# Optimization experiments

Measured on AMD Instinct MI355X. Metric: run time of the kernel, lower is better.

The kernel has to match this reference:

```python
"""Two layers of a hybrid decoder trunk with parallel head groups (Hymba-style).

Each layer:
  h = h + W_o concat[ A(xn), B(xn), C(xn) ],  xn = RMSNorm(h)
     A: chunked causal spatial-gating MLP (gMLP SGU, 128-position chunks, 4 heads x 128)
     B: short gated convolution  B * conv3(C * x)      (4 channel groups x 128)
     C: gated DeltaNet, short conv on q/k/v, per-head decay, chunked (8 heads x 128)
  h = h + W2 relu(W1 RMSNorm(h))^2                   (squared-ReLU MLP, 4*D)
  h = h + (p[i] W_pp) * sigmoid(RMSNorm(h) W_pg)     (per-layer input embedding)
final RMSNorm.

Inputs: x (BATCH, SEQ, D_MODEL), p (DEPTH, BATCH, SEQ, 256), per-layer weights stacked on a
leading DEPTH axis. Output: (BATCH, SEQ, D_MODEL).
"""
import math
import jax, jax.numpy as jnp
from jax import lax
import numpy as np

D_MODEL = 2048
BATCH = 4
SEQ = 4096
DEPTH = 2

PLE_DIM = 256
SG_HEADS = 4
SG_HEAD_DIM = 128
SG_WIDTH = SG_HEADS * SG_HEAD_DIM
SG_CHUNK = 128
SC_GROUPS = 4
SC_GROUP_DIM = 128
SC_WIDTH = SC_GROUPS * SC_GROUP_DIM
SC_KERNEL = 3
GDN_HEADS = 8
GDN_HEAD_DIM = 128
GDN_WIDTH = GDN_HEADS * GDN_HEAD_DIM
GDN_CONV = 4
GDN_CHUNK = 64

MIX_WIDTH = SG_WIDTH + SC_WIDTH + GDN_WIDTH
D_FF = 4 * D_MODEL
EPS = 1e-6

IN_SIZES = (2 * SG_WIDTH, 3 * SC_WIDTH, 3 * GDN_WIDTH, GDN_WIDTH, GDN_HEADS, GDN_HEADS)
IN_COLS = int(sum(IN_SIZES))
IN_SPLITS = [int(s) for s in np.cumsum(IN_SIZES)[:-1]]


def rmsnorm(x, g):
    x32 = x.astype(jnp.float32)
    y = x32 * lax.rsqrt(jnp.mean(x32 * x32, axis=-1, keepdims=True) + EPS)
    return (y * g).astype(x.dtype)


def group_rmsnorm(x, g, n_groups):
    shp = x.shape
    xg = x.reshape(shp[:-1] + (n_groups, shp[-1] // n_groups))
    y = rmsnorm(xg, g.reshape(n_groups, shp[-1] // n_groups))
    return y.reshape(shp)


def layernorm(x, g, b):
    x32 = x.astype(jnp.float32)
    mu = jnp.mean(x32, axis=-1, keepdims=True)
    var = jnp.mean(jnp.square(x32 - mu), axis=-1, keepdims=True)
    return ((x32 - mu) * lax.rsqrt(var + EPS) * g + b).astype(x.dtype)


def causal_dwconv(x, w):
    K = w.shape[0]
    S = x.shape[1]
    xp = jnp.pad(x, ((0, 0), (K - 1, 0), (0, 0)))
    y = xp[:, 0:S] * w[0]
    for j in range(1, K):
        y = y + xp[:, j:j + S] * w[j]
    return y


def spatial_gating(u, v, ln_g, ln_b, w_s, b_s):
    Bsz, S, _ = v.shape
    nc = S // SG_CHUNK
    vh = v.reshape(Bsz, nc, SG_CHUNK, SG_HEADS, SG_HEAD_DIM)
    vh = layernorm(vh, ln_g.reshape(SG_HEADS, SG_HEAD_DIM), ln_b.reshape(SG_HEADS, SG_HEAD_DIM))
    w_causal = jnp.tril(w_s)
    f = jnp.einsum('hts,bnshd->bnthd', w_causal, vh) + jnp.transpose(b_s)[None, None, :, :, None]
    return u * f.reshape(Bsz, S, SG_WIDTH)


def gated_delta_chunked(q, k, v, g, beta):
    """Gated delta rule S_t = a_t S_{t-1} (I - b_t k_t k_t^T) + b_t k_t v_t^T, o_t = S_t^T q_t.
    q, k: (B, S, H, Dk) l2-normalised; v: (B, S, H, Dv); g: (B, S, H) log decay; beta: (B, S, H).
    Computed in float32 with WY chunks of GDN_CHUNK. Returns (B, S, H, Dv)."""
    Bsz, S, H, Dk = q.shape
    Dv = v.shape[-1]
    L = GDN_CHUNK
    nc = S // L

    def chunk4(t):
        return t.reshape(Bsz, nc, L, H, t.shape[-1]).transpose(0, 3, 1, 2, 4)

    def chunk3(t):
        return t.reshape(Bsz, nc, L, H).transpose(0, 3, 1, 2)

    q = chunk4(q.astype(jnp.float32)) * (Dk ** -0.5)
    k = chunk4(k.astype(jnp.float32))
    v = chunk4(v.astype(jnp.float32))
    gc = jnp.cumsum(chunk3(g.astype(jnp.float32)), axis=-1)
    beta = chunk3(beta.astype(jnp.float32))

    incl = jnp.tril(jnp.ones((L, L), dtype=bool))
    strict = jnp.tril(jnp.ones((L, L), dtype=bool), -1)
    diff = gc[..., :, None] - gc[..., None, :]
    decay_incl = jnp.where(incl, jnp.exp(jnp.where(incl, diff, 0.0)), 0.0)
    decay_strict = jnp.where(strict, decay_incl, 0.0)

    kb = k * beta[..., None]
    vb = v * beta[..., None]
    A = jnp.einsum('bhnid,bhnjd->bhnij', kb, k) * decay_strict
    eye = jnp.eye(L, dtype=jnp.float32)
    rhs = jnp.concatenate([vb, kb * jnp.exp(gc)[..., None]], axis=-1)
    sol = lax.linalg.triangular_solve(A + eye, rhs, left_side=True, lower=True,
                                      transpose_a=False, conjugate_a=False, unit_diagonal=True)
    value, kcd = sol[..., :Dv], sol[..., Dv:]

    intra = jnp.einsum('bhnid,bhnjd->bhnij', q, k) * decay_incl
    q_exp = q * jnp.exp(gc)[..., None]
    k_tail = k * jnp.exp(gc[..., -1:] - gc)[..., None]
    g_last = jnp.exp(gc[..., -1])

    def step(state, inp):
        qe, kc, val, intra_c, kt, gl = inp
        v_new = val - jnp.einsum('bhld,bhdv->bhlv', kc, state)
        o = jnp.einsum('bhld,bhdv->bhlv', qe, state) + jnp.einsum('bhij,bhjv->bhiv', intra_c, v_new)
        state = state * gl[..., None, None] + jnp.einsum('bhld,bhlv->bhdv', kt, v_new)
        return state, o

    xs = (jnp.moveaxis(q_exp, 2, 0), jnp.moveaxis(kcd, 2, 0), jnp.moveaxis(value, 2, 0),
          jnp.moveaxis(intra, 2, 0), jnp.moveaxis(k_tail, 2, 0), jnp.moveaxis(g_last, 2, 0))
    s0 = jnp.zeros((Bsz, H, Dk, Dv), jnp.float32)
    _, o = lax.scan(step, s0, xs)
    return o.transpose(1, 0, 3, 2, 4).reshape(Bsz, S, H, Dv)


def l2norm(x):
    x32 = x.astype(jnp.float32)
    return x32 * lax.rsqrt(jnp.sum(x32 * x32, axis=-1, keepdims=True) + EPS)


def hybrid_layer(h, p_i, norm_mix, w_in, sg_ln_g, sg_ln_b, sg_w, sg_b, sc_conv, gdn_conv,
                 gdn_a_log, gdn_dt_bias, gdn_norm, out_norm_a, out_norm_b, w_o, norm_ffn,
                 w_ff1, w_ff2, norm_ple, w_ple_gate, w_ple_proj):
    Bsz, S, _ = h.shape
    xn = rmsnorm(h, norm_mix)
    proj = xn @ w_in
    sg_uv, sc_bcx, gdn_qkv, gdn_z, gdn_a, gdn_b = jnp.split(proj, IN_SPLITS, axis=-1)

    u, v = jnp.split(jax.nn.gelu(sg_uv), 2, axis=-1)
    ya = spatial_gating(u, v, sg_ln_g, sg_ln_b, sg_w, sg_b)
    ya = group_rmsnorm(ya, out_norm_a, SG_HEADS)

    gb, gc_, xin = jnp.split(sc_bcx, 3, axis=-1)
    yb = gb * causal_dwconv(gc_ * xin, sc_conv)
    yb = group_rmsnorm(yb, out_norm_b, SC_GROUPS)

    qkv = jax.nn.silu(causal_dwconv(gdn_qkv, gdn_conv))
    q, k, vv = jnp.split(qkv, 3, axis=-1)
    q = l2norm(q.reshape(Bsz, S, GDN_HEADS, GDN_HEAD_DIM))
    k = l2norm(k.reshape(Bsz, S, GDN_HEADS, GDN_HEAD_DIM))
    vv = vv.reshape(Bsz, S, GDN_HEADS, GDN_HEAD_DIM)
    g = -jnp.exp(gdn_a_log.astype(jnp.float32)) * jax.nn.softplus(
        gdn_a.astype(jnp.float32) + gdn_dt_bias.astype(jnp.float32))
    beta = jax.nn.sigmoid(gdn_b.astype(jnp.float32))
    o = gated_delta_chunked(q, k, vv, g, beta)
    z = gdn_z.reshape(Bsz, S, GDN_HEADS, GDN_HEAD_DIM).astype(jnp.float32)
    yc = (rmsnorm(o, gdn_norm) * jax.nn.silu(z)).reshape(Bsz, S, GDN_WIDTH).astype(h.dtype)

    h = h + jnp.concatenate([ya, yb, yc], axis=-1) @ w_o

    hn = rmsnorm(h, norm_ffn)
    h = h + jnp.square(jax.nn.relu(hn @ w_ff1)) @ w_ff2

    hn = rmsnorm(h, norm_ple)
    h = h + (p_i @ w_ple_proj) * jax.nn.sigmoid(hn @ w_ple_gate)
    return h


def setup_inputs(seed: int = 0) -> dict:
    key = jax.random.key(seed)
    ks = jax.random.split(key, 24)

    def nrm(k, shape, scale):
        return jax.random.normal(k, shape, jnp.float32) * scale

    def gain(k, w):
        return 1.0 + nrm(k, (DEPTH, w), 0.02)

    dt = jnp.exp(jax.random.uniform(ks[11], (DEPTH, GDN_HEADS), jnp.float32,
                                    math.log(1e-3), math.log(1e-1)))
    return {
        "x": nrm(ks[0], (BATCH, SEQ, D_MODEL), 1.0),
        "p": nrm(ks[1], (DEPTH, BATCH, SEQ, PLE_DIM), 1.0),
        "norm_mix": gain(ks[2], D_MODEL),
        "w_in": nrm(ks[3], (DEPTH, D_MODEL, IN_COLS), D_MODEL ** -0.5),
        "sg_ln_g": gain(ks[4], SG_WIDTH),
        "sg_ln_b": nrm(ks[5], (DEPTH, SG_WIDTH), 0.02),
        "sg_w": nrm(ks[6], (DEPTH, SG_HEADS, SG_CHUNK, SG_CHUNK), 0.5 * SG_CHUNK ** -0.5),
        "sg_b": 1.0 + nrm(ks[7], (DEPTH, SG_HEADS, SG_CHUNK), 0.1),
        "sc_conv": nrm(ks[8], (DEPTH, SC_KERNEL, SC_WIDTH), SC_KERNEL ** -0.5),
        "gdn_conv": nrm(ks[9], (DEPTH, GDN_CONV, 3 * GDN_WIDTH), GDN_CONV ** -0.5),
        "gdn_a_log": jnp.log(jax.random.uniform(ks[10], (DEPTH, GDN_HEADS), jnp.float32, 1.0, 16.0)),
        "gdn_dt_bias": dt + jnp.log(-jnp.expm1(-dt)),
        "gdn_norm": gain(ks[12], GDN_HEAD_DIM),
        "out_norm_a": gain(ks[13], SG_WIDTH),
        "out_norm_b": gain(ks[14], SC_WIDTH),
        "w_o": nrm(ks[15], (DEPTH, MIX_WIDTH, D_MODEL), MIX_WIDTH ** -0.5),
        "norm_ffn": gain(ks[16], D_MODEL),
        "w_ff1": nrm(ks[17], (DEPTH, D_MODEL, D_FF), D_MODEL ** -0.5),
        "w_ff2": nrm(ks[18], (DEPTH, D_FF, D_MODEL), D_FF ** -0.5),
        "norm_ple": gain(ks[19], D_MODEL),
        "w_ple_gate": nrm(ks[20], (DEPTH, D_MODEL, D_MODEL), D_MODEL ** -0.5),
        "w_ple_proj": nrm(ks[21], (DEPTH, PLE_DIM, D_MODEL), PLE_DIM ** -0.5),
        "norm_final": 1.0 + nrm(ks[22], (D_MODEL,), 0.02),
    }


def reference(x, p, norm_mix, w_in, sg_ln_g, sg_ln_b, sg_w, sg_b, sc_conv, gdn_conv,
              gdn_a_log, gdn_dt_bias, gdn_norm, out_norm_a, out_norm_b, w_o, norm_ffn,
              w_ff1, w_ff2, norm_ple, w_ple_gate, w_ple_proj, norm_final):
    h = x
    for i in range(DEPTH):
        h = hybrid_layer(h, p[i], norm_mix[i], w_in[i], sg_ln_g[i], sg_ln_b[i], sg_w[i], sg_b[i],
                         sc_conv[i], gdn_conv[i], gdn_a_log[i], gdn_dt_bias[i], gdn_norm[i],
                         out_norm_a[i], out_norm_b[i], w_o[i], norm_ffn[i], w_ff1[i], w_ff2[i],
                         norm_ple[i], w_ple_gate[i], w_ple_proj[i])
    return rmsnorm(h, norm_final)
```

## Files before the change

### kernel.hip

```cpp
#include <hip/hip_runtime.h>
#include <hip/hip_cooperative_groups.h>
#include <cstdio>
#include <cstdint>
#include <cstddef>
namespace cg = cooperative_groups;

#ifndef MK_COOP
#define MK_COOP 1
#endif

#define LAS __attribute__((address_space(3)))
typedef unsigned short bf16_t;
typedef short bf16x8 __attribute__((ext_vector_type(8)));
typedef float f32x4 __attribute__((ext_vector_type(4)));
typedef float f32x2 __attribute__((ext_vector_type(2)));
typedef unsigned u32x4 __attribute__((ext_vector_type(4)));
typedef unsigned u32x2 __attribute__((ext_vector_type(2)));

namespace pg8 {
constexpr int BM = 256, BK = 64, HALF = 128, HTB = HALF * BK * 2, STAGE_BYTES = 8 * HTB, NXCD = 8, WGM = 8;
__host__ __device__ __forceinline__ int lds_byte(int r, int c) { const int st = (r >> 4) * 2 + (c >> 5), rr = r & 15, cc = c & 31, ob = rr * 64 + cc * 2; return st * 1024 + (ob ^ (((ob >> 9) & 1) << 5)); }
__host__ __device__ __forceinline__ void stage_rc(int b, int& R, int& C) { const int st = b / 1024, sb = b % 1024, swz = sb ^ (((sb >> 9) & 1) << 5); R = (st >> 1) * 16 + swz / 64; C = (st & 1) * 32 + (swz % 64) / 2; }
__host__ __device__ __forceinline__ int perm32(int rho) { const int n = rho >> 4, i = rho & 15; return 8 * (i >> 2) + 4 * n + (i & 3); }

struct Unit { int pm, pn; };
struct Gemm { const bf16_t* A; const bf16_t* Bt; int M, N, K; };

struct StaticOrder {
    int nM, nN, nwg, G, c;
    __host__ __device__ void init(int M, int N, int G_, int c_) { nM = M / BM; nN = N / BM; nwg = nM * nN; G = G_; c = c_; }
    __host__ __device__ bool next(int i, Unit& u) const {
        const long L = (long)i * G + c; if (L >= nwg) return false;
        int wgid = (int)L; { const int q = nwg / NXCD, r = nwg % NXCD, xcd = wgid % NXCD, off = wgid / NXCD; wgid = (xcd < r ? xcd * (q + 1) : r * (q + 1) + (xcd - r) * q) + off; }
        const int nig = WGM * nN, gid = wgid / nig, fm = gid * WGM, gsz = (nM - fm) < WGM ? (nM - fm) : WGM;
        u.pm = fm + ((wgid % nig) % gsz); u.pn = (wgid % nig) / gsz; return true;
    }
};

__device__ __forceinline__ unsigned cvt_pk_bf16(float lo, float hi) { unsigned r; asm volatile("v_cvt_pk_bf16_f32 %0, %1, %2" : "=v"(r) : "v"(lo), "v"(hi)); return r; }

template <class Epi>
__device__ __forceinline__ void gemm_phase(LAS unsigned char* lds, const Gemm g, const StaticOrder& S, const Epi& E, const int tid) {
    const int wid = __builtin_amdgcn_readfirstlane(tid >> 6), lane = tid & 63, wr = wid >> 2, wc = wid & 3, fr = lane & 15, fq = lane >> 4;
    int K_ = g.K; asm volatile("" : "+s"(K_)); const int K = K_, nt = K / BK;
    unsigned voffA[2], voffB[2];
#pragma unroll
    for (int i = 0; i < 2; ++i) { int R, C; stage_rc(tid * 16 + i * 8192, R, C); const int Rb = (R & ~31) + perm32(R & 31);
        voffA[i] = (unsigned)(R * K + C) * 2u; voffB[i] = (unsigned)(Rb * K + C) * 2u; }
    const size_t kstep = (size_t)(BK * 2);
    const size_t hstep = (size_t)HALF * K * 2;
    const size_t tstep = 2 * hstep;
    const unsigned ldsw = (unsigned)wid * 1024u;
    const int aoff = lds_byte(wr * 64 + fr, fq * 8), boff = lds_byte(wc * 32 + fr, fq * 8);
#define PG8_SA(b, h) (((b) * 2 + (h)) * HTB)
#define PG8_SB(b, h) ((4 + (b) * 2 + (h)) * HTB)
#define PG8_STAGE(bufoff, gbase, voff) do { _Pragma("unroll") for (int _i = 0; _i < 2; ++_i) \
        __builtin_amdgcn_global_load_lds((const unsigned*)((const char*)(gbase) + (voff)[_i]), (LAS unsigned*)(lds + (bufoff) + ldsw + _i * 8192), 16, 0, 0); } while (0)
#define PG8_LDA(dst, b, h) do { _Pragma("unroll") for (int m = 0; m < 4; ++m) _Pragma("unroll") for (int k = 0; k < 2; ++k) dst[m][k] = *(const LAS bf16x8*)(lds + PG8_SA(b, h) + aoff + m * 2048 + k * 1024); } while (0)
#define PG8_LDB(dst, b, h) do { _Pragma("unroll") for (int n = 0; n < 2; ++n) _Pragma("unroll") for (int k = 0; k < 2; ++k) dst[n][k] = *(const LAS bf16x8*)(lds + PG8_SB(b, h) + boff + n * 2048 + k * 1024); } while (0)
#define PG8_MMA(ai, bj, At, Bt) do { __builtin_amdgcn_s_setprio(1); _Pragma("unroll") for (int m = 0; m < 4; ++m) _Pragma("unroll") for (int n = 0; n < 2; ++n) _Pragma("unroll") for (int k = 0; k < 2; ++k) \
        acc[ai][bj][m][n] = __builtin_amdgcn_mfma_f32_16x16x32_bf16(Bt[n][k], At[m][k], acc[ai][bj][m][n], 0, 0, 0); __builtin_amdgcn_s_setprio(0); } while (0)
#define PG8_WAIT_V(n) asm volatile("s_waitcnt vmcnt(" #n ")" ::: "memory")
#define PG8_WAIT_L(n) asm volatile("s_waitcnt lgkmcnt(" #n ")" ::: "memory")
#define PG8_BAR __builtin_amdgcn_s_barrier()
#define PG8_SCHED __builtin_amdgcn_sched_barrier(0)
    Unit cur, nxt; int ui = 0;
    if (!S.next(0, cur)) return;
    f32x4 acc[2][2][4][2];
#pragma unroll
    for (int a = 0; a < 2; ++a)
#pragma unroll
        for (int b = 0; b < 2; ++b)
#pragma unroll
            for (int m = 0; m < 4; ++m)
#pragma unroll
                for (int n = 0; n < 2; ++n) acc[a][b][m][n] = (f32x4){0.f, 0.f, 0.f, 0.f};
    bf16x8 At[4][2], B0[2][2], B1[2][2];
    const char* cA = (const char*)g.A + (size_t)cur.pm * tstep; const char* cB = (const char*)g.Bt + (size_t)cur.pn * tstep;
    PG8_STAGE(PG8_SB(0, 0), cB, voffB); PG8_STAGE(PG8_SB(0, 1), cB + hstep, voffB); PG8_STAGE(PG8_SA(0, 0), cA, voffA); PG8_STAGE(PG8_SA(0, 1), cA + hstep, voffA);
    if (wr == 1) PG8_BAR;
    PG8_WAIT_V(2); PG8_BAR;
    PG8_STAGE(PG8_SB(1, 0), cB + kstep, voffB); PG8_STAGE(PG8_SA(1, 0), cA + kstep, voffA); PG8_STAGE(PG8_SB(1, 1), cB + hstep + kstep, voffB);
    PG8_WAIT_V(6); PG8_BAR;
    for (;;) {
        const bool has_next = S.next(ui + 1, nxt);
        const char* nA = has_next ? (const char*)g.A + (size_t)nxt.pm * tstep : cA; const char* nB = has_next ? (const char*)g.Bt + (size_t)nxt.pn * tstep : cB;
        for (int t = 0; t < nt; t += 2) {
            const bool last = (t == nt - 2);
            const char* a1 = cA + (size_t)(t + 1) * kstep;
            const char* a2 = last ? nA : cA + (size_t)(t + 2) * kstep; const char* b2 = last ? nB : cB + (size_t)(t + 2) * kstep;
            const char* a3 = a2 + kstep; const char* b3 = b2 + kstep;
            PG8_LDB(B0, 0, 0); PG8_LDB(B1, 0, 1); PG8_SCHED; PG8_LDA(At, 0, 0); PG8_STAGE(PG8_SA(1, 1), a1 + hstep, voffA);
            PG8_WAIT_V(8); PG8_WAIT_L(0); PG8_BAR; PG8_MMA(0, 0, At, B0); PG8_MMA(0, 1, At, B1); PG8_BAR; PG8_SCHED;
            PG8_LDA(At, 0, 1); PG8_STAGE(PG8_SB(0, 0), b2, voffB); PG8_STAGE(PG8_SB(0, 1), b2 + hstep, voffB); PG8_STAGE(PG8_SA(0, 0), a2, voffA);
            PG8_WAIT_V(8); PG8_WAIT_L(0); PG8_BAR; PG8_MMA(1, 0, At, B0); PG8_MMA(1, 1, At, B1); PG8_BAR; PG8_SCHED;
            PG8_LDB(B0, 1, 0); PG8_LDB(B1, 1, 1); PG8_SCHED; PG8_LDA(At, 1, 0); PG8_STAGE(PG8_SA(0, 1), a2 + hstep, voffA);
            PG8_WAIT_V(8); PG8_WAIT_L(0); PG8_BAR; PG8_MMA(0, 0, At, B0); PG8_MMA(0, 1, At, B1); PG8_BAR; PG8_SCHED;
            PG8_LDA(At, 1, 1); PG8_STAGE(PG8_SB(1, 0), b3, voffB); PG8_STAGE(PG8_SB(1, 1), b3 + hstep, voffB); PG8_STAGE(PG8_SA(1, 0), a3, voffA);
            PG8_WAIT_V(8); PG8_WAIT_L(0); PG8_BAR; PG8_MMA(1, 0, At, B0); PG8_MMA(1, 1, At, B1); PG8_BAR; PG8_SCHED;
        }
        if (wr == 0) PG8_BAR;
        E(acc, cur, wr, wc, fr, fq);
        if (!has_next) break;
#pragma unroll
        for (int a = 0; a < 2; ++a)
#pragma unroll
            for (int b = 0; b < 2; ++b)
#pragma unroll
                for (int m = 0; m < 4; ++m)
#pragma unroll
                    for (int n = 0; n < 2; ++n) acc[a][b][m][n] = (f32x4){0.f, 0.f, 0.f, 0.f};
        cur = nxt; cA = nA; cB = nB; ++ui;
        if (wr == 1) PG8_BAR;
    }
    PG8_WAIT_V(0);
    PG8_BAR;
#undef PG8_SA
#undef PG8_SB
#undef PG8_STAGE
#undef PG8_LDA
#undef PG8_LDB
#undef PG8_MMA
#undef PG8_WAIT_V
#undef PG8_WAIT_L
#undef PG8_BAR
#undef PG8_SCHED
}
}

constexpr int TOK = 16384, DM = 2048, SEQL = 4096, FFD = 8192, PLE = 256;
constexpr int INC = 6672, INP = 6912, PJ = 6656;
constexpr int C_U = 0, C_V = 512, C_GB = 1024, C_GC = 1536, C_XI = 2048, C_Q = 2560, C_Z = 5632;
constexpr float EPSF = 1e-6f;
constexpr int NTHREADS = 512, NWAVES = 8;
constexpr int LDS_BYTES = 147456;

constexpr size_t WS_AB = 0;
constexpr size_t WS_GL = 1048576;
constexpr size_t WS_WIN = 2097152;
constexpr size_t WS_WO = WS_WIN + (size_t)INP * DM * 2;
constexpr size_t WS_W1 = WS_WO + (size_t)DM * DM * 2;
constexpr size_t WS_W2 = WS_W1 + (size_t)FFD * DM * 2;
constexpr size_t WS_WG = WS_W2 + (size_t)FFD * DM * 2;
constexpr size_t WS_WP = WS_WG + (size_t)DM * DM * 2;
constexpr size_t WS_P16 = WS_WP + (size_t)DM * PLE * 2;
constexpr size_t WS_XN = WS_P16 + (size_t)TOK * PLE * 2;
constexpr size_t WS_BIG = WS_XN + (size_t)TOK * DM * 2;
constexpr size_t WS_GDN = WS_BIG + (size_t)TOK * FFD * 2;
constexpr size_t GDN_ITEM = 73728;
constexpr size_t WS_END = WS_GDN + 2048 * GDN_ITEM;

struct Args {
    const float *x, *p, *norm_mix, *w_in, *sg_ln_g, *sg_ln_b, *sg_w, *sg_b, *sc_conv, *gdn_conv, *gdn_a_log, *gdn_dt_bias, *gdn_norm,
        *out_norm_a, *out_norm_b, *w_o, *norm_ffn, *w_ff1, *w_ff2, *norm_ple, *w_ple_gate, *w_ple_proj, *norm_final;
    float* out; unsigned char* ws; int ph_lo, ph_hi, coop, pad;
};

__device__ __forceinline__ unsigned pk2(float lo, float hi) { return pg8::cvt_pk_bf16(lo, hi); }
__device__ __forceinline__ float bf2f(unsigned short v) { return __uint_as_float((unsigned)v << 16); }
__device__ __forceinline__ float bflo(unsigned w) { return __uint_as_float(w << 16); }
__device__ __forceinline__ float bfhi(unsigned w) { return __uint_as_float(w & 0xffff0000u); }
__device__ __forceinline__ float wave_sum(float v) {
#pragma unroll
    for (int o = 1; o < 64; o <<= 1) v += __shfl_xor(v, o);
    return v;
}
__device__ __forceinline__ float sigmoidf_(float x) { return 1.0f / (1.0f + __expf(-x)); }
__device__ __forceinline__ float gelu_tanh(float x) { const float y = 1.5957691216057308f * x * (1.0f + 0.044715f * x * x); return x / (1.0f + __expf(-y)); }
__device__ __forceinline__ bf16x8 pack8(const f32x4 a, const f32x4 b) {
    u32x4 w; w.x = pk2(a[0], a[1]); w.y = pk2(a[2], a[3]); w.z = pk2(b[0], b[1]); w.w = pk2(b[2], b[3]);
    return __builtin_bit_cast(bf16x8, w);
}
__host__ __device__ __forceinline__ int kperm(int d) { return (d & ~31) + 8 * ((d >> 2) & 3) + 4 * ((d >> 4) & 1) + (d & 3); }
#define LDS_WAIT() asm volatile("s_waitcnt lgkmcnt(0)" ::: "memory")

#define EPI_LOOP_BEGIN  _Pragma("unroll") for (int ai = 0; ai < 2; ++ai) _Pragma("unroll") for (int m = 0; m < 4; ++m) { const int row = u.pm * 256 + ai * 128 + wr * 64 + m * 16 + fr; \
                        _Pragma("unroll") for (int bj = 0; bj < 2; ++bj) { const int col = u.pn * 256 + bj * 128 + wc * 32 + 8 * fq; f32x4 v0 = acc[ai][bj][m][0], v1 = acc[ai][bj][m][1];
#define EPI_LOOP_END    } }
#define EPI_ARGS const f32x4 (&acc)[2][2][4][2], const pg8::Unit& u, int wr, int wc, int fr, int fq

struct EpiProj {
    bf16_t* P; float* AB;
    __device__ __forceinline__ void operator()(EPI_ARGS) const {
        if (u.pn < 26) {
            const bool act = u.pn < 4;
            EPI_LOOP_BEGIN
                if (act) {
#pragma unroll
                    for (int e = 0; e < 4; ++e) { v0[e] = gelu_tanh(v0[e]); v1[e] = gelu_tanh(v1[e]); }
                }
                u32x4 w; w.x = pk2(v0[0], v0[1]); w.y = pk2(v0[2], v0[3]); w.z = pk2(v1[0], v1[1]); w.w = pk2(v1[2], v1[3]);
                *(u32x4*)(P + (size_t)row * PJ + col) = w;
            EPI_LOOP_END
        } else {
            if (wc == 0 && fq < 2) {
#pragma unroll
                for (int ai = 0; ai < 2; ++ai)
#pragma unroll
                    for (int m = 0; m < 4; ++m) { const int row = u.pm * 256 + ai * 128 + wr * 64 + m * 16 + fr;
                        *(f32x4*)(AB + (size_t)row * 16 + 8 * fq) = acc[ai][0][m][0]; *(f32x4*)(AB + (size_t)row * 16 + 8 * fq + 4) = acc[ai][0][m][1]; }
            }
        }
    }
};
struct EpiRes {
    const float* base; float* out;
    __device__ __forceinline__ void operator()(EPI_ARGS) const {
        EPI_LOOP_BEGIN
            const size_t off = (size_t)row * DM + col;
            const f32x4 b0 = *(const f32x4*)(base + off), b1 = *(const f32x4*)(base + off + 4);
            *(f32x4*)(out + off) = b0 + v0; *(f32x4*)(out + off + 4) = b1 + v1;
        EPI_LOOP_END
    }
};
struct EpiRelu2 {
    bf16_t* O;
    __device__ __forceinline__ void operator()(EPI_ARGS) const {
        EPI_LOOP_BEGIN
#pragma unroll
            for (int e = 0; e < 4; ++e) { const float a = fmaxf(v0[e], 0.f), b = fmaxf(v1[e], 0.f); v0[e] = a * a; v1[e] = b * b; }
            u32x4 w; w.x = pk2(v0[0], v0[1]); w.y = pk2(v0[2], v0[3]); w.z = pk2(v1[0], v1[1]); w.w = pk2(v1[2], v1[3]);
            *(u32x4*)(O + (size_t)row * FFD + col) = w;
        EPI_LOOP_END
    }
};
struct EpiPlain {
    bf16_t* O;
    __device__ __forceinline__ void operator()(EPI_ARGS) const {
        EPI_LOOP_BEGIN
            u32x4 w; w.x = pk2(v0[0], v0[1]); w.y = pk2(v0[2], v0[3]); w.z = pk2(v1[0], v1[1]); w.w = pk2(v1[2], v1[3]);
            *(u32x4*)(O + (size_t)row * DM + col) = w;
        EPI_LOOP_END
    }
};
struct EpiGate {
    const bf16_t* PP; float* out;
    __device__ __forceinline__ void operator()(EPI_ARGS) const {
        EPI_LOOP_BEGIN
            const size_t off = (size_t)row * DM + col;
            const u32x4 pw = *(const u32x4*)(PP + off);
            const f32x4 b0 = *(const f32x4*)(out + off), b1 = *(const f32x4*)(out + off + 4);
            f32x4 o0, o1;
            o0[0] = b0[0] + bflo(pw.x) * sigmoidf_(v0[0]); o0[1] = b0[1] + bfhi(pw.x) * sigmoidf_(v0[1]);
            o0[2] = b0[2] + bflo(pw.y) * sigmoidf_(v0[2]); o0[3] = b0[3] + bfhi(pw.y) * sigmoidf_(v0[3]);
            o1[0] = b1[0] + bflo(pw.z) * sigmoidf_(v1[0]); o1[1] = b1[1] + bfhi(pw.z) * sigmoidf_(v1[1]);
            o1[2] = b1[2] + bflo(pw.w) * sigmoidf_(v1[2]); o1[3] = b1[3] + bfhi(pw.w) * sigmoidf_(v1[3]);
            *(f32x4*)(out + off) = o0; *(f32x4*)(out + off + 4) = o1;
        EPI_LOOP_END
    }
};

__device__ __forceinline__ void transpose_item(const float* W, int K, int N, int Npad, bf16_t* WT, LAS float* scr, int item, int lane) {
    const int nblk = Npad / 32, kb = item / nblk, nb = item % nblk, k0 = 64 * kb, n0 = 32 * nb;
    const int nn = n0 + (lane & 31); const bool ok = nn < N;
#pragma unroll 8
    for (int i = 0; i < 32; ++i) { const int kk = 2 * i + (lane >> 5); scr[kk * 33 + (lane & 31)] = ok ? W[(size_t)(k0 + kk) * N + nn] : 0.f; }
    LDS_WAIT(); asm volatile("" ::: "memory");
    const int c = lane & 7;
#pragma unroll
    for (int j = 0; j < 4; ++j) { const int n = (lane >> 3) + 8 * j; const LAS float* s = scr + (8 * c) * 33 + n;
        u32x4 o; o.x = pk2(s[0 * 33], s[1 * 33]); o.y = pk2(s[2 * 33], s[3 * 33]); o.z = pk2(s[4 * 33], s[5 * 33]); o.w = pk2(s[6 * 33], s[7 * 33]);
        *(u32x4*)(WT + (size_t)(n0 + n) * K + k0 + 8 * c) = o; }
    LDS_WAIT(); asm volatile("" ::: "memory");
}
__device__ __forceinline__ void rms_row_bf16(const float* xrow, const float* g, bf16_t* orow, int lane) {
    const f32x4* xr = (const f32x4*)xrow + lane; const f32x4* gr = (const f32x4*)g + lane;
    f32x4 v[8]; float s = 0.f;
#pragma unroll
    for (int j = 0; j < 8; ++j) { v[j] = xr[64 * j]; s += (v[j][0] * v[j][0] + v[j][1] * v[j][1]) + (v[j][2] * v[j][2] + v[j][3] * v[j][3]); }
    const float rstd = 1.0f / sqrtf(wave_sum(s) * (1.0f / DM) + EPSF);
    u32x2* o8 = (u32x2*)orow + lane;
#pragma unroll
    for (int j = 0; j < 8; ++j) { const f32x4 gg = gr[64 * j]; u32x2 w; w.x = pk2(v[j][0] * rstd * gg[0], v[j][1] * rstd * gg[1]); w.y = pk2(v[j][2] * rstd * gg[2], v[j][3] * rstd * gg[3]); o8[64 * j] = w; }
}
__device__ __forceinline__ void rms_row_f32(const float* xrow, const float* g, float* orow, int lane) {
    const f32x4* xr = (const f32x4*)xrow + lane; const f32x4* gr = (const f32x4*)g + lane;
    f32x4 v[8]; float s = 0.f;
#pragma unroll
    for (int j = 0; j < 8; ++j) { v[j] = xr[64 * j]; s += (v[j][0] * v[j][0] + v[j][1] * v[j][1]) + (v[j][2] * v[j][2] + v[j][3] * v[j][3]); }
    const float rstd = 1.0f / sqrtf(wave_sum(s) * (1.0f / DM) + EPSF);
    f32x4* o = (f32x4*)orow + lane;
#pragma unroll
    for (int j = 0; j < 8; ++j) { const f32x4 gg = gr[64 * j]; o[64 * j] = v[j] * rstd * gg; }
}

__device__ __forceinline__ void gdn_chunk_item(LAS unsigned char* L, int item, const bf16_t* P, const float* AB, const float* convw, const float* a_log, const float* dt_bias,
                                               unsigned char* GDN, float* GL, int tid) {
    const int n = item & 63, bh = item >> 6, h = bh & 7, b = bh >> 3;
    const int tok0 = b * SEQL + n * 64;
    const int wave = tid >> 6, lane = tid & 63, q4 = lane >> 4, c15 = lane & 15;
    LAS bf16_t* Kb = (LAS bf16_t*)(L);
    LAS bf16_t* Qb = (LAS bf16_t*)(L + 17408);
    LAS float* Af = (LAS float*)(L + 34816);
    LAS float* X = (LAS float*)(L + 51200);
    LAS float* gcs = (LAS float*)(L + 116736);
    LAS float* bts = gcs + 64;
    LAS float* egc = gcs + 128;
    unsigned char* gbase = GDN + (size_t)item * GDN_ITEM;
    bf16_t* g_qexp = (bf16_t*)gbase; bf16_t* g_kcd = (bf16_t*)(gbase + 16384); bf16_t* g_ktT = (bf16_t*)(gbase + 32768);
    bf16_t* g_valT = (bf16_t*)(gbase + 49152); bf16_t* g_intra = (bf16_t*)(gbase + 65536);

    if (wave == 0) {
        const float a = AB[(size_t)(tok0 + lane) * 16 + h], bb = AB[(size_t)(tok0 + lane) * 16 + 8 + h];
        const float xs = a + dt_bias[h];
        const float sp = xs > 20.f ? xs : log1pf(__expf(xs));
        float c = -__expf(a_log[h]) * sp;
#pragma unroll
        for (int o = 1; o < 64; o <<= 1) { const float t = __shfl_up(c, o); if (lane >= o) c += t; }
        gcs[lane] = c; bts[lane] = sigmoidf_(bb); egc[lane] = __expf(c);
    }
    __syncthreads();
    if (wave < 6) {
        const int cgi = tid % 48, seg = tid / 48, which = cgi >> 4, cc = (cgi & 15) * 8;
        const int col = C_Q + which * 1024 + h * 128 + cc;
        float w[4][8];
#pragma unroll
        for (int j = 0; j < 4; ++j) { const f32x4 a = *(const f32x4*)(convw + j * 3072 + which * 1024 + h * 128 + cc), bq = *(const f32x4*)(convw + j * 3072 + which * 1024 + h * 128 + cc + 4);
            w[j][0] = a[0]; w[j][1] = a[1]; w[j][2] = a[2]; w[j][3] = a[3]; w[j][4] = bq[0]; w[j][5] = bq[1]; w[j][6] = bq[2]; w[j][7] = bq[3]; }
        float x0[8], x1[8], x2[8], x3[8];
        auto ldrow = [&](int r, float (&dst)[8]) {
            if (n * 64 + r >= 0) { const u32x4 v = *(const u32x4*)(P + (size_t)(tok0 + r) * PJ + col);
                dst[0] = bflo(v.x); dst[1] = bfhi(v.x); dst[2] = bflo(v.y); dst[3] = bfhi(v.y); dst[4] = bflo(v.z); dst[5] = bfhi(v.z); dst[6] = bflo(v.w); dst[7] = bfhi(v.w); }
            else {
#pragma unroll
                for (int e = 0; e < 8; ++e) dst[e] = 0.f; }
        };
        ldrow(seg * 8 - 3, x0); ldrow(seg * 8 - 2, x1); ldrow(seg * 8 - 1, x2);
#pragma unroll
        for (int i = 0; i < 8; ++i) {
            const int t = seg * 8 + i;
            ldrow(t, x3);
            float y[8]; float ss = 0.f;
#pragma unroll
            for (int e = 0; e < 8; ++e) { const float c = w[0][e] * x0[e] + w[1][e] * x1[e] + w[2][e] * x2[e] + w[3][e] * x3[e]; y[e] = c * sigmoidf_(c); ss += y[e] * y[e]; }
            ss += __shfl_xor(ss, 1); ss += __shfl_xor(ss, 2); ss += __shfl_xor(ss, 4); ss += __shfl_xor(ss, 8);
            const float rn = 1.0f / sqrtf(ss + EPSF);
            const float bt = bts[t], eg = egc[t];
            if (which == 0) {
                const float s = rn * 0.08838834764831845f;
                u32x4 o; o.x = pk2(y[0] * s, y[1] * s); o.y = pk2(y[2] * s, y[3] * s); o.z = pk2(y[4] * s, y[5] * s); o.w = pk2(y[6] * s, y[7] * s);
                *(LAS u32x4*)(Qb + t * 136 + cc) = o;
            } else if (which == 1) {
                u32x4 o; o.x = pk2(y[0] * rn, y[1] * rn); o.y = pk2(y[2] * rn, y[3] * rn); o.z = pk2(y[4] * rn, y[5] * rn); o.w = pk2(y[6] * rn, y[7] * rn);
                *(LAS u32x4*)(Kb + t * 136 + cc) = o;
                const float s = rn * bt * eg;
                *(LAS f32x4*)(X + t * 256 + 128 + cc) = (f32x4){y[0] * s, y[1] * s, y[2] * s, y[3] * s};
                *(LAS f32x4*)(X + t * 256 + 128 + cc + 4) = (f32x4){y[4] * s, y[5] * s, y[6] * s, y[7] * s};
            } else {
                *(LAS f32x4*)(X + t * 256 + cc) = (f32x4){y[0] * bt, y[1] * bt, y[2] * bt, y[3] * bt};
                *(LAS f32x4*)(X + t * 256 + cc + 4) = (f32x4){y[4] * bt, y[5] * bt, y[6] * bt, y[7] * bt};
            }
#pragma unroll
            for (int e = 0; e < 8; ++e) { x0[e] = x1[e]; x1[e] = x2[e]; x2[e] = x3[e]; }
        }
    }
    __syncthreads();
    {
        const int ti = wave >> 1;
        bf16x8 ak[4], aq[4];
#pragma unroll
        for (int kb = 0; kb < 4; ++kb) { ak[kb] = *(const LAS bf16x8*)(Kb + (16 * ti + c15) * 136 + 32 * kb + 8 * q4); aq[kb] = *(const LAS bf16x8*)(Qb + (16 * ti + c15) * 136 + 32 * kb + 8 * q4); }
#pragma unroll
        for (int jj = 0; jj < 2; ++jj) {
            const int tj = 2 * (wave & 1) + jj;
            f32x4 dk = (f32x4){0.f, 0.f, 0.f, 0.f}, dq = (f32x4){0.f, 0.f, 0.f, 0.f};
#pragma unroll
            for (int kb = 0; kb < 4; ++kb) { const bf16x8 bk = *(const LAS bf16x8*)(Kb + (16 * tj + c15) * 136 + 32 * kb + 8 * q4);
                dk = __builtin_amdgcn_mfma_f32_16x16x32_bf16(ak[kb], bk, dk, 0, 0, 0); dq = __builtin_amdgcn_mfma_f32_16x16x32_bf16(aq[kb], bk, dq, 0, 0, 0); }
            const int j = 16 * tj + c15; const float gj = gcs[j];
#pragma unroll
            for (int r = 0; r < 4; ++r) { const int i = 16 * ti + 4 * q4 + r;
                const float dec = (j <= i) ? __expf(fminf(gcs[i] - gj, 0.f)) : 0.f;
                Af[i * 64 + j] = (j < i) ? bts[i] * dk[r] * dec : 0.f;
                g_intra[i * 64 + kperm(j)] = (bf16_t)(pk2(dq[r] * dec, 0.f) & 0xffffu); }
        }
    }
    __syncthreads();
    if (tid < 256) {
        const int c = tid;
        float x[64];
#pragma unroll
        for (int i = 0; i < 64; ++i) {
            float a = X[i * 256 + c];
#pragma unroll
            for (int j = 0; j < i; ++j) a -= Af[i * 64 + j] * x[j];
            x[i] = a;
        }
        if (c < 128) {
#pragma unroll
            for (int k = 0; k < 8; ++k) { u32x4 o; o.x = pk2(x[8 * k], x[8 * k + 1]); o.y = pk2(x[8 * k + 2], x[8 * k + 3]); o.z = pk2(x[8 * k + 4], x[8 * k + 5]); o.w = pk2(x[8 * k + 6], x[8 * k + 7]);
                *(u32x4*)(g_valT + c * 64 + 8 * k) = o; }
        } else {
            const int pd = kperm(c - 128);
#pragma unroll
            for (int i = 0; i < 64; ++i) g_kcd[i * 128 + pd] = (bf16_t)(pk2(x[i], 0.f) & 0xffffu);
        }
    } else {
        const int t2 = tid - 256;
        {
            const int l = t2 >> 2, kb = t2 & 3; const float eg = egc[l];
#pragma unroll
            for (int k4 = 0; k4 < 4; ++k4) { float v[8];
#pragma unroll
                for (int e = 0; e < 8; ++e) { const int pos = 8 * k4 + e, qq = pos >> 3, jh = (pos >> 2) & 1, r = pos & 3; v[e] = bf2f(Qb[l * 136 + 32 * kb + 16 * jh + 4 * qq + r]) * eg; }
                u32x4 o; o.x = pk2(v[0], v[1]); o.y = pk2(v[2], v[3]); o.z = pk2(v[4], v[5]); o.w = pk2(v[6], v[7]);
                *(u32x4*)(g_qexp + l * 128 + 32 * kb + 8 * k4) = o; }
        }
        {
            const int d = t2 >> 1, kb2 = t2 & 1; const float glast = gcs[63];
#pragma unroll
            for (int k4 = 0; k4 < 4; ++k4) { float v[8];
#pragma unroll
                for (int e = 0; e < 8; ++e) { const int pos = 8 * k4 + e, qq = pos >> 3, jh = (pos >> 2) & 1, r = pos & 3; const int l = 32 * kb2 + 16 * jh + 4 * qq + r; v[e] = bf2f(Kb[l * 136 + d]) * __expf(glast - gcs[l]); }
                u32x4 o; o.x = pk2(v[0], v[1]); o.y = pk2(v[2], v[3]); o.z = pk2(v[4], v[5]); o.w = pk2(v[6], v[7]);
                *(u32x4*)(g_ktT + d * 64 + 32 * kb2 + 8 * k4) = o; }
        }
        if (t2 == 0) GL[item] = egc[63];
    }
    __syncthreads();
}

__device__ __forceinline__ void gdn_scan(LAS unsigned char* L, int bh, const unsigned char* GDN, const float* GL, const bf16_t* P, const float* gnorm, bf16_t* MIX, int tid) {
    const int h = bh & 7, b = bh >> 3;
    const int wave = tid >> 6, lane = tid & 63, q4 = lane >> 4, c15 = lane & 15;
    LAS unsigned char* Lq = L;
    LAS unsigned char* Lk = L + 17408;
    LAS unsigned char* Lt = L + 34816;
    LAS unsigned char* Li = L + 53248;
    LAS float* Lo = (LAS float*)(L + 62464);
    f32x4 S[8];
#pragma unroll
    for (int T = 0; T < 8; ++T) S[T] = (f32x4){0.f, 0.f, 0.f, 0.f};
    u32x4 pf[7];
    const int c0 = tid, c1 = tid + 512;
#define SCAN_LOAD(nn) do { const unsigned char* gb_ = GDN + (size_t)(bh * 64 + (nn)) * GDN_ITEM; \
        pf[0] = *(const u32x4*)(gb_ + c0 * 16); pf[1] = *(const u32x4*)(gb_ + c1 * 16); \
        pf[2] = *(const u32x4*)(gb_ + 16384 + c0 * 16); pf[3] = *(const u32x4*)(gb_ + 16384 + c1 * 16); \
        pf[4] = *(const u32x4*)(gb_ + 32768 + c0 * 16); pf[5] = *(const u32x4*)(gb_ + 32768 + c1 * 16); \
        pf[6] = *(const u32x4*)(gb_ + 65536 + c0 * 16); } while (0)
#define SCAN_STORE() do { \
        *(LAS u32x4*)(Lq + (c0 >> 4) * 272 + (c0 & 15) * 16) = pf[0]; *(LAS u32x4*)(Lq + (c1 >> 4) * 272 + (c1 & 15) * 16) = pf[1]; \
        *(LAS u32x4*)(Lk + (c0 >> 4) * 272 + (c0 & 15) * 16) = pf[2]; *(LAS u32x4*)(Lk + (c1 >> 4) * 272 + (c1 & 15) * 16) = pf[3]; \
        *(LAS u32x4*)(Lt + (c0 >> 3) * 144 + (c0 & 7) * 16) = pf[4]; *(LAS u32x4*)(Lt + (c1 >> 3) * 144 + (c1 & 7) * 16) = pf[5]; \
        *(LAS u32x4*)(Li + (c0 >> 3) * 144 + (c0 & 7) * 16) = pf[6]; } while (0)
    SCAN_LOAD(0); SCAN_STORE();
    __syncthreads();
    for (int n = 0; n < 64; ++n) {
        if (n + 1 < 64) SCAN_LOAD(n + 1);
        const unsigned char* gb = GDN + (size_t)(bh * 64 + n) * GDN_ITEM;
        const float gl = GL[bh * 64 + n];
        u32x2 vraw[4];
#pragma unroll
        for (int t = 0; t < 4; ++t) vraw[t] = *(const u32x2*)(gb + 49152 + ((16 * wave + c15) * 64 + 16 * t + 4 * q4) * 2);
        bf16x8 Sp[4];
#pragma unroll
        for (int kb = 0; kb < 4; ++kb) Sp[kb] = pack8(S[2 * kb], S[2 * kb + 1]);
        f32x4 Vn[4];
#pragma unroll
        for (int t = 0; t < 4; ++t) {
            f32x4 pa = (f32x4){0.f, 0.f, 0.f, 0.f};
#pragma unroll
            for (int kb = 0; kb < 4; ++kb) { const bf16x8 a = *(const LAS bf16x8*)(Lk + (16 * t + c15) * 272 + (32 * kb + 8 * q4) * 2); pa = __builtin_amdgcn_mfma_f32_16x16x32_bf16(a, Sp[kb], pa, 0, 0, 0); }
            Vn[t] = (f32x4){bflo(vraw[t].x), bfhi(vraw[t].x), bflo(vraw[t].y), bfhi(vraw[t].y)} - pa;
        }
        bf16x8 Vp[2];
        Vp[0] = pack8(Vn[0], Vn[1]); Vp[1] = pack8(Vn[2], Vn[3]);
#pragma unroll
        for (int t = 0; t < 4; ++t) {
            f32x4 o = (f32x4){0.f, 0.f, 0.f, 0.f};
#pragma unroll
            for (int kb = 0; kb < 4; ++kb) { const bf16x8 a = *(const LAS bf16x8*)(Lq + (16 * t + c15) * 272 + (32 * kb + 8 * q4) * 2); o = __builtin_amdgcn_mfma_f32_16x16x32_bf16(a, Sp[kb], o, 0, 0, 0); }
#pragma unroll
            for (int kb = 0; kb < 2; ++kb) { const bf16x8 a = *(const LAS bf16x8*)(Li + (16 * t + c15) * 144 + (32 * kb + 8 * q4) * 2); o = __builtin_amdgcn_mfma_f32_16x16x32_bf16(a, Vp[kb], o, 0, 0, 0); }
#pragma unroll
            for (int r = 0; r < 4; ++r) Lo[(16 * t + 4 * q4 + r) * 132 + 16 * wave + c15] = o[r];
        }
#pragma unroll
        for (int T = 0; T < 8; ++T) {
            f32x4 s = S[T] * gl;
#pragma unroll
            for (int kb = 0; kb < 2; ++kb) { const bf16x8 a = *(const LAS bf16x8*)(Lt + (16 * T + c15) * 144 + (32 * kb + 8 * q4) * 2); s = __builtin_amdgcn_mfma_f32_16x16x32_bf16(a, Vp[kb], s, 0, 0, 0); }
            S[T] = s;
        }
        __syncthreads();
        {
            const int l = tid >> 3, part = tid & 7; const size_t tok = (size_t)b * SEQL + n * 64 + l;
            f32x4 ov[4]; float ss = 0.f;
#pragma unroll
            for (int k = 0; k < 4; ++k) { ov[k] = *(const LAS f32x4*)(Lo + l * 132 + part * 16 + 4 * k); ss += (ov[k][0] * ov[k][0] + ov[k][1] * ov[k][1]) + (ov[k][2] * ov[k][2] + ov[k][3] * ov[k][3]); }
            ss += __shfl_xor(ss, 1); ss += __shfl_xor(ss, 2); ss += __shfl_xor(ss, 4);
            const float rstd = 1.0f / sqrtf(ss * (1.0f / 128.f) + EPSF);
            const u32x4 z0 = *(const u32x4*)(P + tok * PJ + C_Z + h * 128 + part * 16), z1 = *(const u32x4*)(P + tok * PJ + C_Z + h * 128 + part * 16 + 8);
            float zz[16] = {bflo(z0.x), bfhi(z0.x), bflo(z0.y), bfhi(z0.y), bflo(z0.z), bfhi(z0.z), bflo(z0.w), bfhi(z0.w), bflo(z1.x), bfhi(z1.x), bflo(z1.y), bfhi(z1.y), bflo(z1.z), bfhi(z1.z), bflo(z1.w), bfhi(z1.w)};
            float res[16];
#pragma unroll
            for (int k = 0; k < 4; ++k) { const f32x4 gg = *(const f32x4*)(gnorm + part * 16 + 4 * k);
#pragma unroll
                for (int e = 0; e < 4; ++e) { const float z = zz[4 * k + e]; res[4 * k + e] = ov[k][e] * rstd * gg[e] * (z * sigmoidf_(z)); } }
            u32x4 w0, w1; w0.x = pk2(res[0], res[1]); w0.y = pk2(res[2], res[3]); w0.z = pk2(res[4], res[5]); w0.w = pk2(res[6], res[7]);
            w1.x = pk2(res[8], res[9]); w1.y = pk2(res[10], res[11]); w1.z = pk2(res[12], res[13]); w1.w = pk2(res[14], res[15]);
            *(u32x4*)(MIX + tok * DM + 1024 + h * 128 + part * 16) = w0; *(u32x4*)(MIX + tok * DM + 1024 + h * 128 + part * 16 + 8) = w1;
        }
        if (n + 1 < 64) SCAN_STORE();
        __syncthreads();
    }
#undef SCAN_LOAD
#undef SCAN_STORE
}

__device__ __forceinline__ void sgu_item(LAS unsigned char* L, int item, const bf16_t* P, const float* sgw, const float* sgb, const float* lng, const float* lnb, const float* ona, bf16_t* MIX, int tid) {
    const int h = item & 3, n = (item >> 2) & 31, b = item >> 7;
    const size_t tok0 = (size_t)b * SEQL + n * 128;
    const int wave = tid >> 6, lane = tid & 63, q4 = lane >> 4, c15 = lane & 15;
    LAS bf16_t* Wl = (LAS bf16_t*)L;
    LAS bf16_t* Vt = (LAS bf16_t*)(L + 34816);
    {
        const int t = tid >> 2, s0 = (tid & 3) * 32; const float* wr = sgw + (size_t)h * 16384 + t * 128 + s0;
#pragma unroll
        for (int k = 0; k < 4; ++k) { const f32x4 a = *(const f32x4*)(wr + 8 * k), c = *(const f32x4*)(wr + 8 * k + 4); float v[8] = {a[0], a[1], a[2], a[3], c[0], c[1], c[2], c[3]};
#pragma unroll
            for (int e = 0; e < 8; ++e) v[e] = (s0 + 8 * k + e <= t) ? v[e] : 0.f;
            u32x4 o; o.x = pk2(v[0], v[1]); o.y = pk2(v[2], v[3]); o.z = pk2(v[4], v[5]); o.w = pk2(v[6], v[7]);
            *(LAS u32x4*)(Wl + t * 136 + s0 + 8 * k) = o; }
    }
    {
        const int s = tid >> 2, d0 = (tid & 3) * 32; const bf16_t* vr = P + (tok0 + s) * PJ + C_V + h * 128 + d0;
        float v[32]; float sm = 0.f;
#pragma unroll
        for (int k = 0; k < 4; ++k) { const u32x4 w = *(const u32x4*)(vr + 8 * k); v[8 * k] = bflo(w.x); v[8 * k + 1] = bfhi(w.x); v[8 * k + 2] = bflo(w.y); v[8 * k + 3] = bfhi(w.y); v[8 * k + 4] = bflo(w.z); v[8 * k + 5] = bfhi(w.z); v[8 * k + 6] = bflo(w.w); v[8 * k + 7] = bfhi(w.w); }
#pragma unroll
        for (int e = 0; e < 32; ++e) sm += v[e];
        sm += __shfl_xor(sm, 1); sm += __shfl_xor(sm, 2);
        const float mu = sm * (1.0f / 128.f); float sq = 0.f;
#pragma unroll
        for (int e = 0; e < 32; ++e) { v[e] -= mu; sq += v[e] * v[e]; }
        sq += __shfl_xor(sq, 1); sq += __shfl_xor(sq, 2);
        const float rstd = 1.0f / sqrtf(sq * (1.0f / 128.f) + EPSF);
#pragma unroll
        for (int e = 0; e < 32; ++e) { const float y = v[e] * rstd * lng[h * 128 + d0 + e] + lnb[h * 128 + d0 + e]; Vt[(d0 + e) * 136 + s] = (bf16_t)(pk2(y, 0.f) & 0xffffu); }
    }
    __syncthreads();
    {
        f32x4 D[8];
#pragma unroll
        for (int tj = 0; tj < 8; ++tj) D[tj] = (f32x4){0.f, 0.f, 0.f, 0.f};
        const int nkb = (wave >> 1) + 1;
        for (int kb = 0; kb < nkb; ++kb) {
            const bf16x8 a = *(const LAS bf16x8*)(Wl + (16 * wave + c15) * 136 + 32 * kb + 8 * q4);
#pragma unroll
            for (int tj = 0; tj < 8; ++tj) { const bf16x8 bv = *(const LAS bf16x8*)(Vt + (16 * tj + c15) * 136 + 32 * kb + 8 * q4); D[tj] = __builtin_amdgcn_mfma_f32_16x16x32_bf16(a, bv, D[tj], 0, 0, 0); }
        }
        float ss[4] = {0.f, 0.f, 0.f, 0.f};
#pragma unroll
        for (int r = 0; r < 4; ++r) { const int t = 16 * wave + 4 * q4 + r; const float bias = sgb[h * 128 + t]; const bf16_t* ur = P + (tok0 + t) * PJ + C_U + h * 128 + c15;
#pragma unroll
            for (int tj = 0; tj < 8; ++tj) { const float uu = bf2f(ur[16 * tj]); const float y = uu * (D[tj][r] + bias); D[tj][r] = y; ss[r] += y * y; } }
#pragma unroll
        for (int r = 0; r < 4; ++r) { float s = ss[r]; s += __shfl_xor(s, 1); s += __shfl_xor(s, 2); s += __shfl_xor(s, 4); s += __shfl_xor(s, 8); ss[r] = 1.0f / sqrtf(s * (1.0f / 128.f) + EPSF); }
#pragma unroll
        for (int r = 0; r < 4; ++r) { const int t = 16 * wave + 4 * q4 + r; bf16_t* orow = MIX + (tok0 + t) * DM + h * 128 + c15;
#pragma unroll
            for (int tj = 0; tj < 8; ++tj) orow[16 * tj] = (bf16_t)(pk2(D[tj][r] * ss[r] * ona[h * 128 + 16 * tj + c15], 0.f) & 0xffffu); }
    }
    __syncthreads();
}

__device__ __forceinline__ void unpack8(const u32x4 w, float (&v)[8]) { v[0] = bflo(w.x); v[1] = bfhi(w.x); v[2] = bflo(w.y); v[3] = bfhi(w.y); v[4] = bflo(w.z); v[5] = bfhi(w.z); v[6] = bflo(w.w); v[7] = bfhi(w.w); }
__device__ __forceinline__ void shortconv_token(int tok, const bf16_t* P, const float* scw, const float* onb, bf16_t* MIX, int lane) {
    const int c = lane * 8, pos = tok & (SEQL - 1);
    const bf16_t* row = P + (size_t)tok * PJ;
    float gb[8], acc[8];
    unpack8(*(const u32x4*)(row + C_GB + c), gb);
#pragma unroll
    for (int e = 0; e < 8; ++e) acc[e] = 0.f;
#pragma unroll
    for (int j = 0; j < 3; ++j) {
        const int back = 2 - j;
        if (pos - back >= 0) { float g[8], xi[8]; const bf16_t* r2 = row - (size_t)back * PJ;
            unpack8(*(const u32x4*)(r2 + C_GC + c), g); unpack8(*(const u32x4*)(r2 + C_XI + c), xi);
            const f32x4 w0 = *(const f32x4*)(scw + j * 512 + c), w1 = *(const f32x4*)(scw + j * 512 + c + 4);
#pragma unroll
            for (int e = 0; e < 4; ++e) { acc[e] += w0[e] * (g[e] * xi[e]); acc[4 + e] += w1[e] * (g[4 + e] * xi[4 + e]); } }
    }
    float ss = 0.f;
#pragma unroll
    for (int e = 0; e < 8; ++e) { acc[e] *= gb[e]; ss += acc[e] * acc[e]; }
    ss += __shfl_xor(ss, 1); ss += __shfl_xor(ss, 2); ss += __shfl_xor(ss, 4); ss += __shfl_xor(ss, 8);
    const float rstd = 1.0f / sqrtf(ss * (1.0f / 128.f) + EPSF);
    const f32x4 g0 = *(const f32x4*)(onb + c), g1 = *(const f32x4*)(onb + c + 4);
    u32x4 o; o.x = pk2(acc[0] * rstd * g0[0], acc[1] * rstd * g0[1]); o.y = pk2(acc[2] * rstd * g0[2], acc[3] * rstd * g0[3]);
    o.z = pk2(acc[4] * rstd * g1[0], acc[5] * rstd * g1[1]); o.w = pk2(acc[6] * rstd * g1[2], acc[7] * rstd * g1[3]);
    *(u32x4*)(MIX + (size_t)tok * DM + 512 + c) = o;
}


#define XB_TMO      128
#define XB_XCNT(j)  (256  + 64 * (j))
#define XB_XSUB(j)  (1280 + 64 * (j))
#define XB_XGEN(j)  (2304 + 64 * (j))
#define XB_TOP      3328
#define XB_TOPGEN   3392
#define XCD_BAR_WORDS 3456
#define XB_SPIN_CAP (1u << 22)
__device__ __forceinline__ unsigned xb_ld(unsigned* p)              { return __hip_atomic_load(p, __ATOMIC_RELAXED, __HIP_MEMORY_SCOPE_AGENT); }
__device__ __forceinline__ unsigned xb_add(unsigned* p, unsigned v) { return __hip_atomic_fetch_add(p, v, __ATOMIC_RELAXED, __HIP_MEMORY_SCOPE_AGENT); }
__device__ __forceinline__ unsigned xb_xcc_id() { return (unsigned)__builtin_amdgcn_s_getreg((3 << 11) | 20) & 0xFu; }
#define XB_SPIN(cond, bar) do { unsigned _sp = 0; while (cond) { __builtin_amdgcn_s_sleep(1); \
    if ((++_sp & 255u) == 0u) { if (xb_ld(&(bar)[XB_TMO])) break; if (_sp > XB_SPIN_CAP) { atomicAdd(&(bar)[XB_TMO], 1u); break; } } } } while (0)
struct XcdBarrier { unsigned* bar; unsigned x; volatile LAS unsigned* st; };
__device__ __forceinline__ XcdBarrier xcd_barrier_post(unsigned* bar, volatile LAS unsigned* st) {
    XcdBarrier b; b.bar = bar; b.x = xb_xcc_id(); b.st = st;
    if (threadIdx.x == 0) (void)xb_add(&bar[XB_XCNT(b.x)], 1u);
    return b;
}
__device__ __forceinline__ void xcd_barrier_complete(unsigned* bar, unsigned x, unsigned& nloc, unsigned& nx) {
    const unsigned G = gridDim.x * gridDim.y * gridDim.z;
    unsigned sum, cnt, mine, sp = 0u;
    for (;;) {
        sum = 0u; cnt = 0u; mine = 0u;
#pragma unroll
        for (unsigned j = 0; j < 16; ++j) { const unsigned c = xb_ld(&bar[XB_XCNT(j)]); sum += c; cnt += (c > 0u) ? 1u : 0u; mine = (j == x) ? c : mine; }
        if (sum == G) break;
        __builtin_amdgcn_s_sleep(1);
        if ((++sp & 255u) == 0u) { if (xb_ld(&bar[XB_TMO])) break; if (sp > XB_SPIN_CAP) { atomicAdd(&bar[XB_TMO], 1u); break; } }
    }
    nloc = mine > 0u ? mine : 1u; nx = cnt > 0u ? cnt : 1u;
}
__device__ __forceinline__ void xcd_barrier(const XcdBarrier& b) {
    asm volatile("s_waitcnt vmcnt(0)" ::: "memory");
    __syncthreads();
    if (threadIdx.x == 0) {
        unsigned* bar = b.bar;
        __builtin_amdgcn_s_waitcnt(0);
        unsigned nloc = b.st[0], nx = b.st[1];
        if (nloc == 0u) { xcd_barrier_complete(bar, b.x, nloc, nx); b.st[0] = nloc; b.st[1] = nx; }
        const unsigned old = xb_add(&bar[XB_XSUB(b.x)], 1u);
        const unsigned gen = old / nloc;
        if (old + 1u == (gen + 1u) * nloc) {
            __builtin_amdgcn_fence(__ATOMIC_RELEASE, "agent");
            asm volatile("s_waitcnt vmcnt(0)" ::: "memory");
            const unsigned og = xb_add(&bar[XB_TOP], 1u);
            const unsigned tg = og / nx;
            if (og + 1u == (tg + 1u) * nx) xb_add(&bar[XB_TOPGEN], 1u);
            else XB_SPIN(xb_ld(&bar[XB_TOPGEN]) == tg, bar);
            __builtin_amdgcn_fence(__ATOMIC_ACQUIRE, "agent");
            xb_add(&bar[XB_XGEN(b.x)], 1u);
            asm volatile("s_waitcnt vmcnt(0)" ::: "memory");
        } else {
            XB_SPIN(xb_ld(&bar[XB_XGEN(b.x)]) == gen, bar);
            __builtin_amdgcn_fence(__ATOMIC_ACQUIRE, "agent");
            asm volatile("s_waitcnt vmcnt(0)" ::: "memory");
        }
    }
    __syncthreads();
}
constexpr size_t WS_BAR = 1048576 + 65536;
constexpr int LDS_MISC = 131072 + 320;

typedef const char __attribute__((address_space(4))) kchar_t;
#define KARG(field) (*(decltype(Args::field) const __attribute__((address_space(4)))*)(kp + offsetof(Args, field)))
#define PHASE_BEGIN int tid = threadIdx.x; asm volatile("" : "+v"(tid)); const int lane = tid & 63, wave = __builtin_amdgcn_readfirstlane(tid >> 6); \
    const int G = gridDim.x, bx = blockIdx.x, gw = bx * NWAVES + wave, NGW = G * NWAVES; (void)lane; (void)gw; (void)NGW; \
    kchar_t* kp = (kchar_t*)__builtin_amdgcn_kernarg_segment_ptr(); asm volatile("" : "+s"(kp)); \
    unsigned char* ws = KARG(ws); (void)ws; int l = lsel; asm volatile("" : "+s"(l));
#define WSP(T, off) ((T*)(ws + (off)))
__global__ void __launch_bounds__(NTHREADS, 2) hybrid_fwd(Args a) {
    extern __shared__ __attribute__((aligned(16))) unsigned char lds_raw[];
    LAS unsigned char* L = (LAS unsigned char*)lds_raw;
    const int lo = a.ph_lo, hi = a.ph_hi, coop = a.coop;
    if (threadIdx.x < 8) ((LAS unsigned*)(L + LDS_MISC))[threadIdx.x] = 0u;
    __syncthreads();
    XcdBarrier xbar; xbar.bar = (unsigned*)(a.ws + WS_BAR); xbar.x = 0; xbar.st = nullptr;
    if (coop) xbar = xcd_barrier_post((unsigned*)(a.ws + WS_BAR), (volatile LAS unsigned*)(L + LDS_MISC));
    bool first_seam = true;
#ifndef PH_MASK
#define PH_MASK 0xFFFFu
#endif
#define IN(k) (((PH_MASK >> ((k) >= 20 ? 10 : (k) % 10)) & 1u) && lo <= (k) && (k) < hi)
#ifndef PROBE_DUP
#define PROBE_DUP 0u
#endif
#define NREP(k) (1 + (int)((PROBE_DUP >> (k)) & 1u))
#ifndef PROBE_SYNC
#define PROBE_SYNC 1
#endif
#define SEAM() do { if (coop) { for (int s_ = 0; s_ < PROBE_SYNC; ++s_) { if (first_seam) { cg::this_grid().sync(); first_seam = false; } else xcd_barrier(xbar); } } else __syncthreads(); } while (0)

#pragma unroll 1
    for (int lsel = 0; lsel < 2; ++lsel) {
        const int pb = lsel * 10;
        if (IN(pb + 0)) for (int rep_ = 0; rep_ < NREP(0); ++rep_) { if (rep_) __syncthreads();
            PHASE_BEGIN
            LAS float* scr = (LAS float*)(L + wave * 16384);
            constexpr int I_IN = 32 * (INP / 32), I_O = 32 * 64, I_1 = 32 * 256, I_2 = 128 * 64, I_G = 32 * 64, I_P = 4 * 64;
            constexpr int NITEMS = I_IN + I_O + I_1 + I_2 + I_G + I_P;
            for (int it = gw; it < NITEMS; it += NGW) {
                int r = it;
                if (r < I_IN) { transpose_item(KARG(w_in) + (size_t)l * DM * INC, DM, INC, INP, WSP(bf16_t, WS_WIN), scr, r, lane); continue; } r -= I_IN;
                if (r < I_O) { transpose_item(KARG(w_o) + (size_t)l * DM * DM, DM, DM, DM, WSP(bf16_t, WS_WO), scr, r, lane); continue; } r -= I_O;
                if (r < I_1) { transpose_item(KARG(w_ff1) + (size_t)l * DM * FFD, DM, FFD, FFD, WSP(bf16_t, WS_W1), scr, r, lane); continue; } r -= I_1;
                if (r < I_2) { transpose_item(KARG(w_ff2) + (size_t)l * DM * FFD, FFD, DM, DM, WSP(bf16_t, WS_W2), scr, r, lane); continue; } r -= I_2;
                if (r < I_G) { transpose_item(KARG(w_ple_gate) + (size_t)l * DM * DM, DM, DM, DM, WSP(bf16_t, WS_WG), scr, r, lane); continue; } r -= I_G;
                transpose_item(KARG(w_ple_proj) + (size_t)l * PLE * DM, PLE, DM, DM, WSP(bf16_t, WS_WP), scr, r, lane);
            }
            {
                const f32x4* src = (const f32x4*)(KARG(p) + (size_t)l * TOK * PLE); u32x2* dst = WSP(u32x2, WS_P16);
                for (int i = bx * NTHREADS + tid; i < TOK * PLE / 4; i += G * NTHREADS) { const f32x4 v = src[i]; u32x2 w; w.x = pk2(v[0], v[1]); w.y = pk2(v[2], v[3]); dst[i] = w; }
            }
            const float* hsrc = (l == 0) ? KARG(x) : (const float*)KARG(out);
            for (int m = gw; m < TOK; m += NGW) rms_row_bf16(hsrc + (size_t)m * DM, KARG(norm_mix) + l * DM, WSP(bf16_t, WS_XN) + (size_t)m * DM, lane);
        }
        if (IN(pb + 0) && IN(pb + 1)) SEAM();
        if (IN(pb + 1)) for (int rep_ = 0; rep_ < NREP(1); ++rep_) { if (rep_) __syncthreads();
            PHASE_BEGIN
            pg8::Gemm g{WSP(bf16_t, WS_XN), WSP(bf16_t, WS_WIN), TOK, INP, DM}; pg8::StaticOrder S; S.init(TOK, INP, G, bx);
            EpiProj E{WSP(bf16_t, WS_BIG), WSP(float, WS_AB)};
            pg8::gemm_phase<EpiProj>(L, g, S, E, tid);
        }
        if (IN(pb + 1) && IN(pb + 2)) SEAM();
        if (IN(pb + 2)) for (int rep_ = 0; rep_ < NREP(2); ++rep_) { if (rep_) __syncthreads();
            PHASE_BEGIN
            for (int it = bx; it < 2048; it += G)
                gdn_chunk_item(L, it, WSP(bf16_t, WS_BIG), WSP(float, WS_AB), KARG(gdn_conv) + (size_t)l * 4 * 3072, KARG(gdn_a_log) + l * 8, KARG(gdn_dt_bias) + l * 8, ws + WS_GDN, WSP(float, WS_GL), tid);
        }
        if (IN(pb + 2) && IN(pb + 3)) SEAM();
        if (IN(pb + 3)) for (int rep_ = 0; rep_ < NREP(3); ++rep_) { if (rep_) __syncthreads();
            PHASE_BEGIN
            const int nscan = (G > 32) ? 32 : 0;
            if (bx < nscan) {
                gdn_scan(L, bx, ws + WS_GDN, WSP(float, WS_GL), WSP(bf16_t, WS_BIG), KARG(gdn_norm) + l * 128, WSP(bf16_t, WS_XN), tid);
            } else {
                if (nscan == 0) { for (int bh = bx; bh < 32; bh += G) gdn_scan(L, bh, ws + WS_GDN, WSP(float, WS_GL), WSP(bf16_t, WS_BIG), KARG(gdn_norm) + l * 128, WSP(bf16_t, WS_XN), tid); }
                const int rb = bx - nscan, RG = G - nscan;
                for (int it = rb; it < 512; it += RG)
                    sgu_item(L, it, WSP(bf16_t, WS_BIG), KARG(sg_w) + (size_t)l * 4 * 16384, KARG(sg_b) + l * 512, KARG(sg_ln_g) + l * 512, KARG(sg_ln_b) + l * 512, KARG(out_norm_a) + l * 512, WSP(bf16_t, WS_XN), tid);
                for (int tk = rb * NWAVES + wave; tk < TOK; tk += RG * NWAVES)
                    shortconv_token(tk, WSP(bf16_t, WS_BIG), KARG(sc_conv) + l * 3 * 512, KARG(out_norm_b) + l * 512, WSP(bf16_t, WS_XN), lane);
            }
        }
        if (IN(pb + 3) && IN(pb + 4)) SEAM();
        if (IN(pb + 4)) for (int rep_ = 0; rep_ < NREP(4); ++rep_) { if (rep_) __syncthreads();
            PHASE_BEGIN
            pg8::Gemm g{WSP(bf16_t, WS_XN), WSP(bf16_t, WS_WO), TOK, DM, DM}; pg8::StaticOrder S; S.init(TOK, DM, G, bx);
            const float* hsrc = (l == 0) ? KARG(x) : (const float*)KARG(out);
            EpiRes E{hsrc, KARG(out)};
            pg8::gemm_phase<EpiRes>(L, g, S, E, tid);
        }
        if (IN(pb + 4) && IN(pb + 5)) SEAM();
        if (IN(pb + 5)) for (int rep_ = 0; rep_ < NREP(5); ++rep_) { if (rep_) __syncthreads();
            PHASE_BEGIN
            for (int m = gw; m < TOK; m += NGW) rms_row_bf16(KARG(out) + (size_t)m * DM, KARG(norm_ffn) + l * DM, WSP(bf16_t, WS_XN) + (size_t)m * DM, lane);
        }
        if (IN(pb + 5) && IN(pb + 6)) SEAM();
        if (IN(pb + 6)) for (int rep_ = 0; rep_ < NREP(6); ++rep_) { if (rep_) __syncthreads();
            PHASE_BEGIN
            pg8::Gemm g{WSP(bf16_t, WS_XN), WSP(bf16_t, WS_W1), TOK, FFD, DM}; pg8::StaticOrder S; S.init(TOK, FFD, G, bx);
            EpiRelu2 E{WSP(bf16_t, WS_BIG)};
            pg8::gemm_phase<EpiRelu2>(L, g, S, E, tid);
        }
        if (IN(pb + 6) && IN(pb + 7)) SEAM();
        if (IN(pb + 7)) for (int rep_ = 0; rep_ < NREP(7); ++rep_) { if (rep_) __syncthreads();
            PHASE_BEGIN
            pg8::Gemm g{WSP(bf16_t, WS_BIG), WSP(bf16_t, WS_W2), TOK, DM, FFD}; pg8::StaticOrder S; S.init(TOK, DM, G, bx);
            EpiRes E{KARG(out), KARG(out)};
            pg8::gemm_phase<EpiRes>(L, g, S, E, tid);
        }
        if (IN(pb + 7) && IN(pb + 8)) SEAM();
        if (IN(pb + 8)) for (int rep_ = 0; rep_ < NREP(8); ++rep_) {
            PHASE_BEGIN
            for (int m = gw; m < TOK; m += NGW) rms_row_bf16(KARG(out) + (size_t)m * DM, KARG(norm_ple) + l * DM, WSP(bf16_t, WS_XN) + (size_t)m * DM, lane);
        }
        if (IN(pb + 8)) for (int rep_ = 0; rep_ < NREP(10); ++rep_) {
            __syncthreads();
            PHASE_BEGIN
            pg8::Gemm g{WSP(bf16_t, WS_P16), WSP(bf16_t, WS_WP), TOK, DM, PLE}; pg8::StaticOrder S; S.init(TOK, DM, G, bx);
            EpiPlain E{WSP(bf16_t, WS_BIG)};
            pg8::gemm_phase<EpiPlain>(L, g, S, E, tid);
        }
        if (IN(pb + 8) && IN(pb + 9)) SEAM();
        if (IN(pb + 9)) for (int rep_ = 0; rep_ < NREP(9); ++rep_) { if (rep_) __syncthreads();
            PHASE_BEGIN
            pg8::Gemm g{WSP(bf16_t, WS_XN), WSP(bf16_t, WS_WG), TOK, DM, DM}; pg8::StaticOrder S; S.init(TOK, DM, G, bx);
            EpiGate E{WSP(bf16_t, WS_BIG), KARG(out)};
            pg8::gemm_phase<EpiGate>(L, g, S, E, tid);
        }
        if (IN(pb + 9) && IN(pb + 10)) SEAM();
    }
    if (IN(20)) {
        const int lsel = 0;
        PHASE_BEGIN
        for (int m = gw; m < TOK; m += NGW) rms_row_f32(KARG(out) + (size_t)m * DM, KARG(norm_final), KARG(out) + (size_t)m * DM, lane);
    }
#undef IN
#undef SEAM
}

extern "C" void kernel_launch(void* const* d_in, const int* in_sizes, int n_in, void* d_out, int out_size, void* d_ws, size_t ws_size, hipStream_t stream) {
    static int grid = 0;
    if (grid == 0) {
        if (n_in != 23 || out_size != TOK * DM || ws_size < WS_END) { fprintf(stderr, "kernel_launch: unexpected shapes (n_in %d out %d ws %zu need %zu)\n", n_in, out_size, ws_size, (size_t)WS_END); grid = -1; return; }
        int dev = 0, cus = 0, per_cu = 0;
        hipGetDevice(&dev);
        hipDeviceGetAttribute(&cus, hipDeviceAttributeMultiprocessorCount, dev);
        if (hipFuncSetAttribute((const void*)hybrid_fwd, hipFuncAttributeMaxDynamicSharedMemorySize, LDS_BYTES) != hipSuccess) { fprintf(stderr, "kernel_launch: hipFuncSetAttribute failed\n"); grid = -1; return; }
        if (hipOccupancyMaxActiveBlocksPerMultiprocessor(&per_cu, (const void*)hybrid_fwd, NTHREADS, LDS_BYTES) != hipSuccess || per_cu < 1) { fprintf(stderr, "kernel_launch: occupancy query gave %d\n", per_cu); per_cu = 1; }
        (void)hipGetLastError();
        grid = cus * per_cu;
    }
    if (grid < 0) return;
    Args a{};
    const float** f = (const float**)&a;
    for (int i = 0; i < 23; ++i) f[i] = (const float*)d_in[i];
    a.out = (float*)d_out; a.ws = (unsigned char*)d_ws;
#if MK_COOP
    if (hipMemsetAsync((char*)d_ws + WS_BAR, 0, 16384, stream) != hipSuccess) { fprintf(stderr, "kernel_launch: memset failed\n"); return; }
    a.ph_lo = 0; a.ph_hi = 21; a.coop = 1;
    void* args[] = {&a};
    hipError_t e = hipLaunchCooperativeKernel((const void*)hybrid_fwd, dim3(grid), dim3(NTHREADS), args, LDS_BYTES, stream);
    if (e != hipSuccess) fprintf(stderr, "cooperative launch failed: %s (grid %d)\n", hipGetErrorString(e), grid);
#else
    for (int ph = 0; ph < 21; ++ph) {
        a.ph_lo = ph; a.ph_hi = ph + 1; a.coop = 0;
        hipLaunchKernelGGL(hybrid_fwd, dim3(grid), dim3(NTHREADS), LDS_BYTES, stream, a);
    }
#endif
}
```

Measured before the change: 5.206 ms.

## Pipeline GDN chunk prep and scan: prefetch loads, batch MFMAs, lighter barriers

In the GDN chunk routine, all eleven conv input rows are loaded before the first barrier. The triangular solve now prefetches rows of A from LDS one iteration ahead and splits the accumulation into two chains. In the scan, V is staged through LDS alongside the other operands, the z gate and decay factor are prefetched, and the gnorm gain is cached in LDS. The MFMA work is regrouped so fragment loads are issued in batches ahead of compute, fenced with sched_barrier. __syncthreads is replaced with a cheaper LDS-wait-plus-s_barrier macro, and thread ids are computed via mbcnt. The aim is to hide global and LDS latency in the serial DeltaNet scan, at the cost of more registers and LDS use.

```diff
diff --git a/kernel.hip b/kernel.hip
--- a/kernel.hip
+++ b/kernel.hip
@@ -173,6 +173,7 @@
 }
 __host__ __device__ __forceinline__ int kperm(int d) { return (d & ~31) + 8 * ((d >> 2) & 3) + 4 * ((d >> 4) & 1) + (d & 3); }
 #define LDS_WAIT() asm volatile("s_waitcnt lgkmcnt(0)" ::: "memory")
+#define LBAR() do { asm volatile("s_waitcnt lgkmcnt(0)" ::: "memory"); __builtin_amdgcn_s_barrier(); asm volatile("" ::: "memory"); } while (0)
 
 #define EPI_LOOP_BEGIN  _Pragma("unroll") for (int ai = 0; ai < 2; ++ai) _Pragma("unroll") for (int m = 0; m < 4; ++m) { const int row = u.pm * 256 + ai * 128 + wr * 64 + m * 16 + fr; \
                         _Pragma("unroll") for (int bj = 0; bj < 2; ++bj) { const int col = u.pn * 256 + bj * 128 + wc * 32 + 8 * fq; f32x4 v0 = acc[ai][bj][m][0], v1 = acc[ai][bj][m][1];
@@ -285,7 +286,8 @@
 }
 
 __device__ __forceinline__ void gdn_chunk_item(LAS unsigned char* L, int item, const bf16_t* P, const float* AB, const float* convw, const float* a_log, const float* dt_bias,
-                                               unsigned char* GDN, float* GL, int tid) {
+                                               unsigned char* GDN, float* GL, int tid_in) {
+    int tid = tid_in; asm volatile("" : "+v"(tid));
     const int n = item & 63, bh = item >> 6, h = bh & 7, b = bh >> 3;
     const int tok0 = b * SEQL + n * 64;
     const int wave = tid >> 6, lane = tid & 63, q4 = lane >> 4, c15 = lane & 15;
@@ -300,6 +302,14 @@
     bf16_t* g_qexp = (bf16_t*)gbase; bf16_t* g_kcd = (bf16_t*)(gbase + 16384); bf16_t* g_ktT = (bf16_t*)(gbase + 32768);
     bf16_t* g_valT = (bf16_t*)(gbase + 49152); bf16_t* g_intra = (bf16_t*)(gbase + 65536);
 
+    const int cgi = tid % 48, seg = tid / 48, which = cgi >> 4, cc = (cgi & 15) * 8;
+    const int col = C_Q + which * 1024 + h * 128 + cc;
+    u32x4 raw[11];
+    if (wave < 6) {
+#pragma unroll
+        for (int i = 0; i < 11; ++i) { const int r = seg * 8 - 3 + i;
+            if (n * 64 + r >= 0) raw[i] = *(const u32x4*)(P + (size_t)(tok0 + r) * PJ + col); else raw[i] = (u32x4){0u, 0u, 0u, 0u}; }
+    }
     if (wave == 0) {
         const float a = AB[(size_t)(tok0 + lane) * 16 + h], bb = AB[(size_t)(tok0 + lane) * 16 + 8 + h];
         const float xs = a + dt_bias[h];
@@ -309,27 +319,20 @@
         for (int o = 1; o < 64; o <<= 1) { const float t = __shfl_up(c, o); if (lane >= o) c += t; }
         gcs[lane] = c; bts[lane] = sigmoidf_(bb); egc[lane] = __expf(c);
     }
-    __syncthreads();
+    LBAR();
     if (wave < 6) {
-        const int cgi = tid % 48, seg = tid / 48, which = cgi >> 4, cc = (cgi & 15) * 8;
-        const int col = C_Q + which * 1024 + h * 128 + cc;
         float w[4][8];
 #pragma unroll
         for (int j = 0; j < 4; ++j) { const f32x4 a = *(const f32x4*)(convw + j * 3072 + which * 1024 + h * 128 + cc), bq = *(const f32x4*)(convw + j * 3072 + which * 1024 + h * 128 + cc + 4);
             w[j][0] = a[0]; w[j][1] = a[1]; w[j][2] = a[2]; w[j][3] = a[3]; w[j][4] = bq[0]; w[j][5] = bq[1]; w[j][6] = bq[2]; w[j][7] = bq[3]; }
         float x0[8], x1[8], x2[8], x3[8];
-        auto ldrow = [&](int r, float (&dst)[8]) {
-            if (n * 64 + r >= 0) { const u32x4 v = *(const u32x4*)(P + (size_t)(tok0 + r) * PJ + col);
-                dst[0] = bflo(v.x); dst[1] = bfhi(v.x); dst[2] = bflo(v.y); dst[3] = bfhi(v.y); dst[4] = bflo(v.z); dst[5] = bfhi(v.z); dst[6] = bflo(v.w); dst[7] = bfhi(v.w); }
-            else {
-#pragma unroll
-                for (int e = 0; e < 8; ++e) dst[e] = 0.f; }
-        };
-        ldrow(seg * 8 - 3, x0); ldrow(seg * 8 - 2, x1); ldrow(seg * 8 - 1, x2);
+        auto ldrow = [&](int i, float (&dst)[8]) { const u32x4 v = raw[i];
+            dst[0] = bflo(v.x); dst[1] = bfhi(v.x); dst[2] = bflo(v.y); dst[3] = bfhi(v.y); dst[4] = bflo(v.z); dst[5] = bfhi(v.z); dst[6] = bflo(v.w); dst[7] = bfhi(v.w); };
+        ldrow(0, x0); ldrow(1, x1); ldrow(2, x2);
 #pragma unroll
         for (int i = 0; i < 8; ++i) {
             const int t = seg * 8 + i;
-            ldrow(t, x3);
+            ldrow(i + 3, x3);
             float y[8]; float ss = 0.f;
 #pragma unroll
             for (int e = 0; e < 8; ++e) { const float c = w[0][e] * x0[e] + w[1][e] * x1[e] + w[2][e] * x2[e] + w[3][e] * x3[e]; y[e] = c * sigmoidf_(c); ss += y[e] * y[e]; }
@@ -352,9 +355,10 @@
             }
 #pragma unroll
             for (int e = 0; e < 8; ++e) { x0[e] = x1[e]; x1[e] = x2[e]; x2[e] = x3[e]; }
-        }
-    }
-    __syncthreads();
+            __builtin_amdgcn_sched_barrier(0);
+        }
+    }
+    LBAR();
     {
         const int ti = wave >> 1;
         bf16x8 ak[4], aq[4];
@@ -375,16 +379,32 @@
                 g_intra[i * 64 + kperm(j)] = (bf16_t)(pk2(dq[r] * dec, 0.f) & 0xffffu); }
         }
     }
-    __syncthreads();
-    if (tid < 256) {
-        const int c = tid;
+    LBAR();
+    int tid2 = tid; asm volatile("" : "+v"(tid2));
+    if (tid2 < 256) {
+        const int c = tid2;
         float x[64];
+        f32x4 arA[2][4], arB[12]; float xin[2];
+        xin[0] = X[c]; xin[1] = X[256 + c]; arA[1][0] = *(const LAS f32x4*)(Af + 64);
 #pragma unroll
         for (int i = 0; i < 64; ++i) {
-            float a = X[i * 256 + c];
-#pragma unroll
-            for (int j = 0; j < i; ++j) a -= Af[i * 64 + j] * x[j];
-            x[i] = a;
+            if (i >= 1 && i + 1 < 64) {
+#pragma unroll
+                for (int qd = 0; qd < ((i + 4) / 4 < 4 ? (i + 4) / 4 : 4); ++qd) arA[(i + 1) & 1][qd] = *(const LAS f32x4*)(Af + (i + 1) * 64 + 4 * qd);
+                xin[(i + 1) & 1] = X[(i + 1) * 256 + c];
+            }
+            if (i > 16) {
+#pragma unroll
+                for (int qd = 4; qd < (i + 3) / 4; ++qd) arB[qd - 4] = *(const LAS f32x4*)(Af + i * 64 + 4 * qd);
+            }
+            __builtin_amdgcn_sched_barrier(0);
+            float a0 = xin[i & 1], a1 = 0.f;
+#pragma unroll
+            for (int j = 0; j < (i < 16 ? i : 16); ++j) { if (j & 1) a1 -= arA[i & 1][j >> 2][j & 3] * x[j]; else a0 -= arA[i & 1][j >> 2][j & 3] * x[j]; }
+#pragma unroll
+            for (int j = 16; j < i; ++j) { if (j & 1) a1 -= arB[(j >> 2) - 4][j & 3] * x[j]; else a0 -= arB[(j >> 2) - 4][j & 3] * x[j]; }
+            x[i] = a0 + a1;
+            __builtin_amdgcn_sched_barrier(0);
         }
         if (c < 128) {
 #pragma unroll
@@ -396,7 +416,7 @@
             for (int i = 0; i < 64; ++i) g_kcd[i * 128 + pd] = (bf16_t)(pk2(x[i], 0.f) & 0xffffu);
         }
     } else {
-        const int t2 = tid - 256;
+        const int t2 = tid2 - 256;
         {
             const int l = t2 >> 2, kb = t2 & 3; const float eg = egc[l];
 #pragma unroll
@@ -417,7 +437,7 @@
         }
         if (t2 == 0) GL[item] = egc[63];
     }
-    __syncthreads();
+    LBAR();
 }
 
 __device__ __forceinline__ void gdn_scan(LAS unsigned char* L, int bh, const unsigned char* GDN, const float* GL, const bf16_t* P, const float* gnorm, bf16_t* MIX, int tid) {
@@ -427,82 +447,118 @@
     LAS unsigned char* Lk = L + 17408;
     LAS unsigned char* Lt = L + 34816;
     LAS unsigned char* Li = L + 53248;
-    LAS float* Lo = (LAS float*)(L + 62464);
+    LAS unsigned char* Lv = L + 62464;
+    LAS float* Lo = (LAS float*)(L + 80896);
     f32x4 S[8];
 #pragma unroll
     for (int T = 0; T < 8; ++T) S[T] = (f32x4){0.f, 0.f, 0.f, 0.f};
-    u32x4 pf[7];
+    u32x4 pf[9];
     const int c0 = tid, c1 = tid + 512;
+    const int fl = tid >> 3, fpart = tid & 7;
+    LAS float* Lg = (LAS float*)(L + 114688);
+    if (tid < 128) Lg[tid] = gnorm[tid];
 #define SCAN_LOAD(nn) do { const unsigned char* gb_ = GDN + (size_t)(bh * 64 + (nn)) * GDN_ITEM; \
         pf[0] = *(const u32x4*)(gb_ + c0 * 16); pf[1] = *(const u32x4*)(gb_ + c1 * 16); \
         pf[2] = *(const u32x4*)(gb_ + 16384 + c0 * 16); pf[3] = *(const u32x4*)(gb_ + 16384 + c1 * 16); \
         pf[4] = *(const u32x4*)(gb_ + 32768 + c0 * 16); pf[5] = *(const u32x4*)(gb_ + 32768 + c1 * 16); \
-        pf[6] = *(const u32x4*)(gb_ + 65536 + c0 * 16); } while (0)
+        pf[6] = *(const u32x4*)(gb_ + 65536 + c0 * 16); \
+        pf[7] = *(const u32x4*)(gb_ + 49152 + c0 * 16); pf[8] = *(const u32x4*)(gb_ + 49152 + c1 * 16); } while (0)
 #define SCAN_STORE() do { \
         *(LAS u32x4*)(Lq + (c0 >> 4) * 272 + (c0 & 15) * 16) = pf[0]; *(LAS u32x4*)(Lq + (c1 >> 4) * 272 + (c1 & 15) * 16) = pf[1]; \
         *(LAS u32x4*)(Lk + (c0 >> 4) * 272 + (c0 & 15) * 16) = pf[2]; *(LAS u32x4*)(Lk + (c1 >> 4) * 272 + (c1 & 15) * 16) = pf[3]; \
         *(LAS u32x4*)(Lt + (c0 >> 3) * 144 + (c0 & 7) * 16) = pf[4]; *(LAS u32x4*)(Lt + (c1 >> 3) * 144 + (c1 & 7) * 16) = pf[5]; \
-        *(LAS u32x4*)(Li + (c0 >> 3) * 144 + (c0 & 7) * 16) = pf[6]; } while (0)
+        *(LAS u32x4*)(Li + (c0 >> 3) * 144 + (c0 & 7) * 16) = pf[6]; \
+        *(LAS u32x4*)(Lv + (c0 >> 3) * 144 + (c0 & 7) * 16) = pf[7]; *(LAS u32x4*)(Lv + (c1 >> 3) * 144 + (c1 & 7) * 16) = pf[8]; } while (0)
     SCAN_LOAD(0); SCAN_STORE();
+    float gl_next = GL[bh * 64];
     __syncthreads();
     for (int n = 0; n < 64; ++n) {
-        if (n + 1 < 64) SCAN_LOAD(n + 1);
-        const unsigned char* gb = GDN + (size_t)(bh * 64 + n) * GDN_ITEM;
-        const float gl = GL[bh * 64 + n];
-        u32x2 vraw[4];
-#pragma unroll
-        for (int t = 0; t < 4; ++t) vraw[t] = *(const u32x2*)(gb + 49152 + ((16 * wave + c15) * 64 + 16 * t + 4 * q4) * 2);
+        const float gl = gl_next;
+        if (n + 1 < 64) { SCAN_LOAD(n + 1); gl_next = GL[bh * 64 + n + 1]; }
+        const size_t tok = (size_t)b * SEQL + n * 64 + fl;
+        const u32x4 z0 = *(const u32x4*)(P + tok * PJ + C_Z + h * 128 + fpart * 16), z1 = *(const u32x4*)(P + tok * PJ + C_Z + h * 128 + fpart * 16 + 8);
         bf16x8 Sp[4];
 #pragma unroll
         for (int kb = 0; kb < 4; ++kb) Sp[kb] = pack8(S[2 * kb], S[2 * kb + 1]);
+        u32x2 vr[4];
+#pragma unroll
+        for (int t = 0; t < 4; ++t) vr[t] = *(const LAS u32x2*)(Lv + (16 * wave + c15) * 144 + (16 * t + 4 * q4) * 2);
+        f32x4 pa[4], oo[4];
+#pragma unroll
+        for (int t = 0; t < 4; ++t) { pa[t] = (f32x4){0.f, 0.f, 0.f, 0.f}; oo[t] = (f32x4){0.f, 0.f, 0.f, 0.f}; }
+#pragma unroll
+        for (int hh = 0; hh < 2; ++hh) {
+            bf16x8 fk[2][4], fq[2][4];
+#pragma unroll
+            for (int tt = 0; tt < 2; ++tt)
+#pragma unroll
+                for (int kb = 0; kb < 4; ++kb) { fk[tt][kb] = *(const LAS bf16x8*)(Lk + (16 * (2 * hh + tt) + c15) * 272 + (32 * kb + 8 * q4) * 2); fq[tt][kb] = *(const LAS bf16x8*)(Lq + (16 * (2 * hh + tt) + c15) * 272 + (32 * kb + 8 * q4) * 2); }
+            __builtin_amdgcn_sched_barrier(0);
+#pragma unroll
+            for (int kb = 0; kb < 4; ++kb)
+#pragma unroll
+                for (int tt = 0; tt < 2; ++tt) { pa[2 * hh + tt] = __builtin_amdgcn_mfma_f32_16x16x32_bf16(fk[tt][kb], Sp[kb], pa[2 * hh + tt], 0, 0, 0); oo[2 * hh + tt] = __builtin_amdgcn_mfma_f32_16x16x32_bf16(fq[tt][kb], Sp[kb], oo[2 * hh + tt], 0, 0, 0); }
+            __builtin_amdgcn_sched_barrier(0);
+        }
         f32x4 Vn[4];
 #pragma unroll
-        for (int t = 0; t < 4; ++t) {
-            f32x4 pa = (f32x4){0.f, 0.f, 0.f, 0.f};
-#pragma unroll
-            for (int kb = 0; kb < 4; ++kb) { const bf16x8 a = *(const LAS bf16x8*)(Lk + (16 * t + c15) * 272 + (32 * kb + 8 * q4) * 2); pa = __builtin_amdgcn_mfma_f32_16x16x32_bf16(a, Sp[kb], pa, 0, 0, 0); }
-            Vn[t] = (f32x4){bflo(vraw[t].x), bfhi(vraw[t].x), bflo(vraw[t].y), bfhi(vraw[t].y)} - pa;
-        }
+        for (int t = 0; t < 4; ++t) Vn[t] = (f32x4){bflo(vr[t].x), bfhi(vr[t].x), bflo(vr[t].y), bfhi(vr[t].y)} - pa[t];
         bf16x8 Vp[2];
         Vp[0] = pack8(Vn[0], Vn[1]); Vp[1] = pack8(Vn[2], Vn[3]);
-#pragma unroll
-        for (int t = 0; t < 4; ++t) {
-            f32x4 o = (f32x4){0.f, 0.f, 0.f, 0.f};
-#pragma unroll
-            for (int kb = 0; kb < 4; ++kb) { const bf16x8 a = *(const LAS bf16x8*)(Lq + (16 * t + c15) * 272 + (32 * kb + 8 * q4) * 2); o = __builtin_amdgcn_mfma_f32_16x16x32_bf16(a, Sp[kb], o, 0, 0, 0); }
-#pragma unroll
-            for (int kb = 0; kb < 2; ++kb) { const bf16x8 a = *(const LAS bf16x8*)(Li + (16 * t + c15) * 144 + (32 * kb + 8 * q4) * 2); o = __builtin_amdgcn_mfma_f32_16x16x32_bf16(a, Vp[kb], o, 0, 0, 0); }
-#pragma unroll
-            for (int r = 0; r < 4; ++r) Lo[(16 * t + 4 * q4 + r) * 132 + 16 * wave + c15] = o[r];
-        }
-#pragma unroll
-        for (int T = 0; T < 8; ++T) {
-            f32x4 s = S[T] * gl;
-#pragma unroll
-            for (int kb = 0; kb < 2; ++kb) { const bf16x8 a = *(const LAS bf16x8*)(Lt + (16 * T + c15) * 144 + (32 * kb + 8 * q4) * 2); s = __builtin_amdgcn_mfma_f32_16x16x32_bf16(a, Vp[kb], s, 0, 0, 0); }
-            S[T] = s;
-        }
-        __syncthreads();
         {
-            const int l = tid >> 3, part = tid & 7; const size_t tok = (size_t)b * SEQL + n * 64 + l;
+            bf16x8 fi[4][2], ft[4][2];
+#pragma unroll
+            for (int t = 0; t < 4; ++t)
+#pragma unroll
+                for (int kb = 0; kb < 2; ++kb) { fi[t][kb] = *(const LAS bf16x8*)(Li + (16 * t + c15) * 144 + (32 * kb + 8 * q4) * 2); ft[t][kb] = *(const LAS bf16x8*)(Lt + (16 * t + c15) * 144 + (32 * kb + 8 * q4) * 2); }
+            __builtin_amdgcn_sched_barrier(0);
+#pragma unroll
+            for (int T = 0; T < 4; ++T) S[T] = S[T] * gl;
+#pragma unroll
+            for (int kb = 0; kb < 2; ++kb)
+#pragma unroll
+                for (int t = 0; t < 4; ++t) { oo[t] = __builtin_amdgcn_mfma_f32_16x16x32_bf16(fi[t][kb], Vp[kb], oo[t], 0, 0, 0); S[t] = __builtin_amdgcn_mfma_f32_16x16x32_bf16(ft[t][kb], Vp[kb], S[t], 0, 0, 0); }
+            __builtin_amdgcn_sched_barrier(0);
+        }
+        {
+            bf16x8 ft[4][2];
+#pragma unroll
+            for (int t = 0; t < 4; ++t)
+#pragma unroll
+                for (int kb = 0; kb < 2; ++kb) ft[t][kb] = *(const LAS bf16x8*)(Lt + (16 * (4 + t) + c15) * 144 + (32 * kb + 8 * q4) * 2);
+#pragma unroll
+            for (int t = 0; t < 4; ++t)
+#pragma unroll
+                for (int r = 0; r < 4; ++r) Lo[(16 * t + 4 * q4 + r) * 132 + 16 * wave + c15] = oo[t][r];
+            __builtin_amdgcn_sched_barrier(0);
+#pragma unroll
+            for (int T = 4; T < 8; ++T) S[T] = S[T] * gl;
+#pragma unroll
+            for (int kb = 0; kb < 2; ++kb)
+#pragma unroll
+                for (int t = 0; t < 4; ++t) S[4 + t] = __builtin_amdgcn_mfma_f32_16x16x32_bf16(ft[t][kb], Vp[kb], S[4 + t], 0, 0, 0);
+            __builtin_amdgcn_sched_barrier(0);
+        }
+        LBAR();
+        {
+            u32x4 zp0 = z0, zp1 = z1; asm volatile("" : "+v"(zp0), "+v"(zp1));
             f32x4 ov[4]; float ss = 0.f;
 #pragma unroll
-            for (int k = 0; k < 4; ++k) { ov[k] = *(const LAS f32x4*)(Lo + l * 132 + part * 16 + 4 * k); ss += (ov[k][0] * ov[k][0] + ov[k][1] * ov[k][1]) + (ov[k][2] * ov[k][2] + ov[k][3] * ov[k][3]); }
+            for (int k = 0; k < 4; ++k) { ov[k] = *(const LAS f32x4*)(Lo + fl * 132 + fpart * 16 + 4 * k); ss += (ov[k][0] * ov[k][0] + ov[k][1] * ov[k][1]) + (ov[k][2] * ov[k][2] + ov[k][3] * ov[k][3]); }
             ss += __shfl_xor(ss, 1); ss += __shfl_xor(ss, 2); ss += __shfl_xor(ss, 4);
             const float rstd = 1.0f / sqrtf(ss * (1.0f / 128.f) + EPSF);
-            const u32x4 z0 = *(const u32x4*)(P + tok * PJ + C_Z + h * 128 + part * 16), z1 = *(const u32x4*)(P + tok * PJ + C_Z + h * 128 + part * 16 + 8);
-            float zz[16] = {bflo(z0.x), bfhi(z0.x), bflo(z0.y), bfhi(z0.y), bflo(z0.z), bfhi(z0.z), bflo(z0.w), bfhi(z0.w), bflo(z1.x), bfhi(z1.x), bflo(z1.y), bfhi(z1.y), bflo(z1.z), bfhi(z1.z), bflo(z1.w), bfhi(z1.w)};
+            float zz[16] = {bflo(zp0.x), bfhi(zp0.x), bflo(zp0.y), bfhi(zp0.y), bflo(zp0.z), bfhi(zp0.z), bflo(zp0.w), bfhi(zp0.w), bflo(zp1.x), bfhi(zp1.x), bflo(zp1.y), bfhi(zp1.y), bflo(zp1.z), bfhi(zp1.z), bflo(zp1.w), bfhi(zp1.w)};
             float res[16];
 #pragma unroll
-            for (int k = 0; k < 4; ++k) { const f32x4 gg = *(const f32x4*)(gnorm + part * 16 + 4 * k);
-#pragma unroll
-                for (int e = 0; e < 4; ++e) { const float z = zz[4 * k + e]; res[4 * k + e] = ov[k][e] * rstd * gg[e] * (z * sigmoidf_(z)); } }
+            for (int k = 0; k < 4; ++k) { const f32x4 gq = *(const LAS f32x4*)(Lg + fpart * 16 + 4 * k);
+#pragma unroll
+                for (int e = 0; e < 4; ++e) { const float z = zz[4 * k + e]; res[4 * k + e] = ov[k][e] * rstd * gq[e] * (z * __builtin_amdgcn_rcpf(1.0f + __expf(-z))); } }
             u32x4 w0, w1; w0.x = pk2(res[0], res[1]); w0.y = pk2(res[2], res[3]); w0.z = pk2(res[4], res[5]); w0.w = pk2(res[6], res[7]);
             w1.x = pk2(res[8], res[9]); w1.y = pk2(res[10], res[11]); w1.z = pk2(res[12], res[13]); w1.w = pk2(res[14], res[15]);
-            *(u32x4*)(MIX + tok * DM + 1024 + h * 128 + part * 16) = w0; *(u32x4*)(MIX + tok * DM + 1024 + h * 128 + part * 16 + 8) = w1;
+            *(u32x4*)(MIX + tok * DM + 1024 + h * 128 + fpart * 16) = w0; *(u32x4*)(MIX + tok * DM + 1024 + h * 128 + fpart * 16 + 8) = w1;
         }
         if (n + 1 < 64) SCAN_STORE();
-        __syncthreads();
+        LBAR();
     }
 #undef SCAN_LOAD
 #undef SCAN_STORE
@@ -608,9 +664,9 @@
 #define XB_SPIN(cond, bar) do { unsigned _sp = 0; while (cond) { __builtin_amdgcn_s_sleep(1); \
     if ((++_sp & 255u) == 0u) { if (xb_ld(&(bar)[XB_TMO])) break; if (_sp > XB_SPIN_CAP) { atomicAdd(&(bar)[XB_TMO], 1u); break; } } } } while (0)
 struct XcdBarrier { unsigned* bar; unsigned x; volatile LAS unsigned* st; };
-__device__ __forceinline__ XcdBarrier xcd_barrier_post(unsigned* bar, volatile LAS unsigned* st) {
+__device__ __forceinline__ XcdBarrier xcd_barrier_post(unsigned* bar, volatile LAS unsigned* st, int tid) {
     XcdBarrier b; b.bar = bar; b.x = xb_xcc_id(); b.st = st;
-    if (threadIdx.x == 0) (void)xb_add(&bar[XB_XCNT(b.x)], 1u);
+    if (tid == 0) (void)xb_add(&bar[XB_XCNT(b.x)], 1u);
     return b;
 }
 __device__ __forceinline__ void xcd_barrier_complete(unsigned* bar, unsigned x, unsigned& nloc, unsigned& nx) {
@@ -626,10 +682,10 @@
     }
     nloc = mine > 0u ? mine : 1u; nx = cnt > 0u ? cnt : 1u;
 }
-__device__ __forceinline__ void xcd_barrier(const XcdBarrier& b) {
+__device__ __forceinline__ void xcd_barrier(const XcdBarrier& b, int tid) {
     asm volatile("s_waitcnt vmcnt(0)" ::: "memory");
     __syncthreads();
-    if (threadIdx.x == 0) {
+    if (tid == 0) {
         unsigned* bar = b.bar;
         __builtin_amdgcn_s_waitcnt(0);
         unsigned nloc = b.st[0], nx = b.st[1];
@@ -659,7 +715,8 @@
 
 typedef const char __attribute__((address_space(4))) kchar_t;
 #define KARG(field) (*(decltype(Args::field) const __attribute__((address_space(4)))*)(kp + offsetof(Args, field)))
-#define PHASE_BEGIN int tid = threadIdx.x; asm volatile("" : "+v"(tid)); const int lane = tid & 63, wave = __builtin_amdgcn_readfirstlane(tid >> 6); \
+#define MYTID() (wave0 * 64 + (int)__builtin_amdgcn_mbcnt_hi(~0u, __builtin_amdgcn_mbcnt_lo(~0u, 0u)))
+#define PHASE_BEGIN int tid = MYTID(); asm volatile("" : "+v"(tid)); const int lane = tid & 63, wave = __builtin_amdgcn_readfirstlane(tid >> 6); \
     const int G = gridDim.x, bx = blockIdx.x, gw = bx * NWAVES + wave, NGW = G * NWAVES; (void)lane; (void)gw; (void)NGW; \
     kchar_t* kp = (kchar_t*)__builtin_amdgcn_kernarg_segment_ptr(); asm volatile("" : "+s"(kp)); \
     unsigned char* ws = KARG(ws); (void)ws; int l = lsel; asm volatile("" : "+s"(l));
@@ -668,10 +725,11 @@
     extern __shared__ __attribute__((aligned(16))) unsigned char lds_raw[];
     LAS unsigned char* L = (LAS unsigned char*)lds_raw;
     const int lo = a.ph_lo, hi = a.ph_hi, coop = a.coop;
-    if (threadIdx.x < 8) ((LAS unsigned*)(L + LDS_MISC))[threadIdx.x] = 0u;
+    const int wave0 = __builtin_amdgcn_readfirstlane(threadIdx.x >> 6);
+    { const int t0 = MYTID(); if (t0 < 8) ((LAS unsigned*)(L + LDS_MISC))[t0] = 0u; }
     __syncthreads();
     XcdBarrier xbar; xbar.bar = (unsigned*)(a.ws + WS_BAR); xbar.x = 0; xbar.st = nullptr;
-    if (coop) xbar = xcd_barrier_post((unsigned*)(a.ws + WS_BAR), (volatile LAS unsigned*)(L + LDS_MISC));
+    if (coop) xbar = xcd_barrier_post((unsigned*)(a.ws + WS_BAR), (volatile LAS unsigned*)(L + LDS_MISC), MYTID());
     bool first_seam = true;
 #ifndef PH_MASK
 #define PH_MASK 0xFFFFu
@@ -684,7 +742,7 @@
 #ifndef PROBE_SYNC
 #define PROBE_SYNC 1
 #endif
-#define SEAM() do { if (coop) { for (int s_ = 0; s_ < PROBE_SYNC; ++s_) { if (first_seam) { cg::this_grid().sync(); first_seam = false; } else xcd_barrier(xbar); } } else __syncthreads(); } while (0)
+#define SEAM() do { if (coop) { for (int s_ = 0; s_ < PROBE_SYNC; ++s_) { if (first_seam) { cg::this_grid().sync(); first_seam = false; } else xcd_barrier(xbar, MYTID()); } } else __syncthreads(); } while (0)
 
 #pragma unroll 1
     for (int lsel = 0; lsel < 2; ++lsel) {
```

After: 4.735 ms. 1.1x faster.
